# Kernel tuning notes

Hardware: AMD Instinct MI355X
Metric: run time of the kernel (lower is better)

Reference implementation:

```python
import jax, jax.numpy as jnp
from jax import lax


D_MODEL = 2048
BATCH = 4
SEQ = 4096
DEPTH = 4

D_MIX = D_MODEL
CHUNK = 128
SGU_WIDTH = D_MIX // 4
SGU_GROUPS = 4
SGU_GROUP_DIM = SGU_WIDTH // SGU_GROUPS
HGRN_WIDTH = D_MIX // 4
HGRN_HEADS = 4
HGRN_HEAD_DIM = HGRN_WIDTH // HGRN_HEADS
MLA_HEADS = 8
MLA_V_DIM = (D_MIX - SGU_WIDTH - HGRN_WIDTH) // MLA_HEADS
MLA_NOPE_DIM = 128
MLA_ROPE_DIM = 64
MLA_QK_DIM = MLA_NOPE_DIM + MLA_ROPE_DIM
Q_LORA_RANK = D_MODEL // 4
KV_LORA_RANK = D_MODEL // 4
ROPE_THETA = 10000.0
ATTN_BLOCK = 128
N_GROUPS = 4
EXPERTS_PER_GROUP = 8
N_EXPERTS = N_GROUPS * EXPERTS_PER_GROUP
TOP_K = 2
D_EXPERT = D_MODEL // 4
MOE_BLOCK = 128
NORM_EPS = 1e-5
DEEPNORM_ALPHA = (2 * DEPTH) ** 0.25
DEEPNORM_BETA = (8 * DEPTH) ** -0.25
IN_SPLITS = (SGU_WIDTH, SGU_WIDTH, HGRN_WIDTH, HGRN_WIDTH, HGRN_WIDTH, HGRN_WIDTH, Q_LORA_RANK, KV_LORA_RANK, MLA_ROPE_DIM)
D_IN = SGU_WIDTH * 2 + HGRN_WIDTH * 4 + Q_LORA_RANK + KV_LORA_RANK + MLA_ROPE_DIM


def _split_points():
    pts, acc = [], 0
    for w in IN_SPLITS[:-1]:
        acc += w
        pts.append(acc)
    return pts


def layer_norm(x, g, b):
    xf = x.astype(jnp.float32)
    mu = jnp.mean(xf, axis=-1, keepdims=True)
    var = jnp.mean(jnp.square(xf - mu), axis=-1, keepdims=True)
    return ((xf - mu) * lax.rsqrt(var + NORM_EPS) * g.astype(jnp.float32) + b.astype(jnp.float32)).astype(x.dtype)


def rms_norm(x, g):
    xf = x.astype(jnp.float32)
    ms = jnp.mean(jnp.square(xf), axis=-1, keepdims=True)
    return (xf * lax.rsqrt(ms + NORM_EPS) * g.astype(jnp.float32)).astype(x.dtype)


def rope_tables(positions):
    inv = 1.0 / (ROPE_THETA ** (jnp.arange(0, MLA_ROPE_DIM, 2, dtype=jnp.float32) / MLA_ROPE_DIM))
    ang = positions.astype(jnp.float32)[..., None] * inv
    return jnp.cos(ang), jnp.sin(ang)


def apply_rope(x, cos, sin):
    x1, x2 = jnp.split(x.astype(jnp.float32), 2, axis=-1)
    return jnp.concatenate([x1 * cos - x2 * sin, x2 * cos + x1 * sin], axis=-1).astype(x.dtype)


def chunked_spatial_gating(u, v, ln_g, ln_b, ws, bs):
    B, S, _ = u.shape
    nc = S // CHUNK
    v = layer_norm(v, ln_g, ln_b).reshape(B, nc, CHUNK, SGU_GROUPS, SGU_GROUP_DIM)
    causal = jnp.tril(jnp.ones((CHUNK, CHUNK), dtype=bool))
    ws = jnp.where(causal[None], ws, jnp.zeros_like(ws))
    mixed = jnp.einsum('gts,bcsgd->bctgd', ws, v) + bs.T[:, :, None]
    return u * mixed.reshape(B, S, SGU_WIDTH).astype(u.dtype)


def _to_chunks(t):
    B, S, H, D = t.shape
    return t.reshape(B, S // CHUNK, CHUNK, H, D).transpose(1, 0, 3, 2, 4)


def gated_chunk_recurrence(q, k, v, log_f):
    B, S, H, K = q.shape
    V = v.shape[-1]
    causal = jnp.tril(jnp.ones((CHUNK, CHUNK), dtype=bool))

    def step(state, inp):
        qc, kc, vc, gc = inp
        G = jnp.cumsum(gc, axis=2)
        diff = G[:, :, :, None, :] - G[:, :, None, :, :]
        decay = jnp.exp(jnp.where(causal[None, None, :, :, None], diff, -jnp.inf))
        A = jnp.einsum('bhtk,bhtsk,bhsk->bhts', qc, decay, kc)
        o = jnp.einsum('bhts,bhsv->bhtv', A, vc) + jnp.einsum('bhtk,bhkv->bhtv', qc * jnp.exp(G), state)
        G_last = G[:, :, -1:, :]
        new_state = jnp.exp(G_last[:, :, 0, :])[..., None] * state + jnp.einsum('bhsk,bhsv->bhkv', kc * jnp.exp(G_last - G), vc)
        return new_state, o

    init = jnp.zeros((B, H, K, V), jnp.float32)
    _, o = lax.scan(step, init, (_to_chunks(q), _to_chunks(k), _to_chunks(v), _to_chunks(log_f)))
    return o.transpose(1, 0, 3, 2, 4).reshape(B, S, H, V)


def hgrn2_mixer(q_in, f_in, i_in, g_in, lb, norm_g):
    B, S, _ = q_in.shape
    H, K = HGRN_HEADS, HGRN_HEAD_DIM
    q = jax.nn.silu(q_in.astype(jnp.float32))
    fx = f_in.astype(jnp.float32)
    lb = lb.astype(jnp.float32)
    log_f = jnp.logaddexp(jnp.log(lb), jnp.log1p(-lb) + jax.nn.log_sigmoid(fx))
    k = (1.0 - lb) * jax.nn.sigmoid(-fx)
    v = i_in.astype(jnp.float32)
    heads = lambda t: t.reshape(B, S, H, K)
    o = gated_chunk_recurrence(heads(q), heads(k), heads(v), heads(log_f))
    o = rms_norm(o, norm_g.reshape(H, K)).reshape(B, S, HGRN_WIDTH)
    return (o * jax.nn.silu(g_in.astype(jnp.float32))).astype(q_in.dtype)


def causal_block_attention(q, k, v):
    B, S, H, DQK = q.shape
    nq = S // ATTN_BLOCK
    scale = DQK ** -0.5
    qb = q.reshape(B, nq, ATTN_BLOCK, H, DQK).transpose(1, 0, 2, 3, 4)
    key_pos = jnp.arange(S)

    def one_block(args):
        q_blk, blk = args
        s = jnp.einsum('bqhd,bkhd->bhqk', q_blk, k).astype(jnp.float32) * scale
        q_pos = blk * ATTN_BLOCK + jnp.arange(ATTN_BLOCK)
        s = jnp.where(key_pos[None, :] <= q_pos[:, None], s, -jnp.inf)
        p = jax.nn.softmax(s, axis=-1).astype(v.dtype)
        return jnp.einsum('bhqk,bkhd->bqhd', p, v)

    o = lax.map(one_block, (qb, jnp.arange(nq)))
    return o.transpose(1, 0, 2, 3, 4).reshape(B, S, H, v.shape[-1])


def mla_mixer(c_q, c_kv, k_rope, qn_g, w_uq, kvn_g, w_ukv, cos, sin):
    B, S, _ = c_q.shape
    q = (rms_norm(c_q, qn_g) @ w_uq).reshape(B, S, MLA_HEADS, MLA_QK_DIM)
    q_nope, q_rope = q[..., :MLA_NOPE_DIM], q[..., MLA_NOPE_DIM:]
    q_rope = apply_rope(q_rope, cos[:, :, None, :], sin[:, :, None, :])
    kv = (rms_norm(c_kv, kvn_g) @ w_ukv).reshape(B, S, MLA_HEADS, MLA_NOPE_DIM + MLA_V_DIM)
    k_nope, v = kv[..., :MLA_NOPE_DIM], kv[..., MLA_NOPE_DIM:]
    k_rope = apply_rope(k_rope, cos, sin)
    q = jnp.concatenate([q_nope, q_rope], axis=-1)
    k = jnp.concatenate([k_nope, jnp.broadcast_to(k_rope[:, :, None, :], (B, S, MLA_HEADS, MLA_ROPE_DIM))], axis=-1)
    o = causal_block_attention(q, k, v)
    return o.reshape(B, S, MLA_HEADS * MLA_V_DIM)


def hierarchical_moe(x, wg_r, bg_r, we_r, be_r, w_gate, w_up, w_down):
    B, S, D = x.shape
    N = B * S
    xt = x.reshape(N, D)
    group_prob = jax.nn.softmax((xt @ wg_r + bg_r).astype(jnp.float32), axis=-1)
    g_val, g_idx = lax.top_k(group_prob, 1)
    exp_logits = (xt @ we_r + be_r).astype(jnp.float32).reshape(N, N_GROUPS, EXPERTS_PER_GROUP)
    in_group = exp_logits[jnp.arange(N), g_idx[:, 0]]
    e_val, e_idx = lax.top_k(in_group, TOP_K)
    gates = g_val * jax.nn.softmax(e_val, axis=-1)
    experts = g_idx * EXPERTS_PER_GROUP + e_idx
    NK = N * TOP_K
    flat_e = experts.reshape(NK)
    flat_tok = jnp.repeat(jnp.arange(N, dtype=jnp.int32), TOP_K)
    flat_g = gates.reshape(NK)
    order = jnp.argsort(flat_e)
    se = flat_e[order]
    counts = jnp.bincount(flat_e, length=N_EXPERTS)
    padded = ((counts + MOE_BLOCK - 1) // MOE_BLOCK) * MOE_BLOCK
    pad_end = jnp.cumsum(padded)
    pad_start = pad_end - padded
    raw_start = jnp.cumsum(counts) - counts
    dest = pad_start[se] + jnp.arange(NK) - raw_start[se]
    P = ((NK + MOE_BLOCK - 1) // MOE_BLOCK) * MOE_BLOCK + N_EXPERTS * MOE_BLOCK
    nb = P // MOE_BLOCK
    slot_tok = jnp.full((P,), N, dtype=jnp.int32).at[dest].set(flat_tok[order])
    slot_gate = jnp.zeros((P,), jnp.float32).at[dest].set(flat_g[order])
    blk_exp = jnp.minimum(jnp.searchsorted(pad_end, jnp.arange(nb) * MOE_BLOCK, side='right'), N_EXPERTS - 1)
    x_pad = jnp.concatenate([xt, jnp.zeros((1, D), xt.dtype)], axis=0)
    xs = x_pad[slot_tok].reshape(nb, MOE_BLOCK, D)

    def run_block(args):
        xb, e = args
        h = jax.nn.silu(xb @ w_gate[e]) * (xb @ w_up[e])
        return h @ w_down[e]

    ys = lax.map(run_block, (xs, blk_exp)).reshape(P, D)
    out = jnp.zeros((N + 1, D), x.dtype).at[slot_tok].add(ys * slot_gate[:, None].astype(ys.dtype))
    return out[:N].reshape(B, S, D)


def setup_inputs(seed: int = 0) -> dict:
    key = jax.random.key(seed)
    ks = jax.random.split(key, 26)
    f32 = jnp.float32
    L = DEPTH

    def nrm(k, shape, scale):
        return jax.random.normal(k, shape, f32) * scale

    x = nrm(ks[0], (BATCH, SEQ, D_MODEL), 1.0)
    offset = jax.random.randint(ks[1], (BATCH, 1), 0, 1024, dtype=jnp.int32)
    positions = offset + jnp.arange(SEQ, dtype=jnp.int32)[None, :]
    return {
        'x': x,
        'positions': positions,
        'w_in': nrm(ks[2], (L, D_MODEL, D_IN), D_MODEL ** -0.5),
        'sgu_ln_g': 1.0 + nrm(ks[3], (L, SGU_WIDTH), 0.02),
        'sgu_ln_b': nrm(ks[4], (L, SGU_WIDTH), 0.02),
        'sgu_ws': nrm(ks[5], (L, SGU_GROUPS, CHUNK, CHUNK), CHUNK ** -0.5),
        'sgu_b': 1.0 + nrm(ks[6], (L, SGU_GROUPS, CHUNK), 0.1),
        'hgrn_lb_logits': nrm(ks[7], (L, HGRN_WIDTH), 1.0),
        'hgrn_norm_g': 1.0 + nrm(ks[8], (L, HGRN_WIDTH), 0.02),
        'mla_qn_g': 1.0 + nrm(ks[9], (L, Q_LORA_RANK), 0.02),
        'mla_w_uq': nrm(ks[10], (L, Q_LORA_RANK, MLA_HEADS * MLA_QK_DIM), Q_LORA_RANK ** -0.5),
        'mla_kvn_g': 1.0 + nrm(ks[11], (L, KV_LORA_RANK), 0.02),
        'mla_w_ukv': nrm(ks[12], (L, KV_LORA_RANK, MLA_HEADS * (MLA_NOPE_DIM + MLA_V_DIM)), KV_LORA_RANK ** -0.5),
        'w_out': nrm(ks[13], (L, D_MIX, D_MODEL), DEEPNORM_BETA * D_MIX ** -0.5),
        'ln1_g': 1.0 + nrm(ks[14], (L, D_MODEL), 0.02),
        'ln1_b': nrm(ks[15], (L, D_MODEL), 0.02),
        'router_group_w': nrm(ks[16], (L, D_MODEL, N_GROUPS), D_MODEL ** -0.5),
        'router_group_b': nrm(ks[17], (L, N_GROUPS), 0.01),
        'router_expert_w': nrm(ks[18], (L, D_MODEL, N_EXPERTS), D_MODEL ** -0.5),
        'router_expert_b': nrm(ks[19], (L, N_EXPERTS), 0.01),
        'expert_w_gate': nrm(ks[20], (L, N_EXPERTS, D_MODEL, D_EXPERT), D_MODEL ** -0.5),
        'expert_w_up': nrm(ks[21], (L, N_EXPERTS, D_MODEL, D_EXPERT), DEEPNORM_BETA * D_MODEL ** -0.5),
        'expert_w_down': nrm(ks[22], (L, N_EXPERTS, D_EXPERT, D_MODEL), DEEPNORM_BETA * D_EXPERT ** -0.5),
        'ln2_g': 1.0 + nrm(ks[23], (L, D_MODEL), 0.02),
        'ln2_b': nrm(ks[24], (L, D_MODEL), 0.02),
    }


def reference(x, positions, w_in, sgu_ln_g, sgu_ln_b, sgu_ws, sgu_b, hgrn_lb_logits, hgrn_norm_g, mla_qn_g, mla_w_uq, mla_kvn_g, mla_w_ukv, w_out, ln1_g, ln1_b, router_group_w, router_group_b, router_expert_w, router_expert_b, expert_w_gate, expert_w_up, expert_w_down, ln2_g, ln2_b):
    cos, sin = rope_tables(positions)
    lb_cum = jnp.cumsum(jax.nn.softmax(hgrn_lb_logits.astype(jnp.float32), axis=0), axis=0)
    lower_bounds = lb_cum - lb_cum[0:1]
    split_points = _split_points()
    for l in range(DEPTH):
        h = x @ w_in[l]
        a_u, a_v, b_q, b_f, b_i, b_g, c_q, c_kv, c_kr = jnp.split(h, split_points, axis=-1)
        y_a = chunked_spatial_gating(jax.nn.gelu(a_u), jax.nn.gelu(a_v), sgu_ln_g[l], sgu_ln_b[l], sgu_ws[l], sgu_b[l])
        y_b = hgrn2_mixer(b_q, b_f, b_i, b_g, lower_bounds[l], hgrn_norm_g[l])
        y_c = mla_mixer(c_q, c_kv, c_kr, mla_qn_g[l], mla_w_uq[l], mla_kvn_g[l], mla_w_ukv[l], cos, sin)
        mix = jnp.concatenate([y_a, y_b.astype(y_a.dtype), y_c.astype(y_a.dtype)], axis=-1) @ w_out[l]
        x = layer_norm(DEEPNORM_ALPHA * x + mix, ln1_g[l], ln1_b[l])
        ffn = hierarchical_moe(x, router_group_w[l], router_group_b[l], router_expert_w[l], router_expert_b[l], expert_w_gate[l], expert_w_up[l], expert_w_down[l])
        x = layer_norm(DEEPNORM_ALPHA * x + ffn, ln2_g[l], ln2_b[l])
    return x
```

## Files before the change

### kernel.hip

```cpp
#include <hip/hip_runtime.h>
#include <cstdio>
#include <cstdint>

#define DI __device__ __forceinline__
#define LAS __attribute__((address_space(3)))
typedef unsigned short bf16_t;
typedef short bf16x8 __attribute__((ext_vector_type(8)));
typedef short s16x4 __attribute__((ext_vector_type(4)));
typedef float f32x2 __attribute__((ext_vector_type(2)));
typedef float f32x4 __attribute__((ext_vector_type(4)));
typedef float f32x16 __attribute__((ext_vector_type(16)));
typedef unsigned u32x2 __attribute__((ext_vector_type(2)));
typedef unsigned u32x4 __attribute__((ext_vector_type(4)));
typedef __bf16 bf2_t __attribute__((ext_vector_type(2)));

constexpr int DM = 2048, BATCH = 4, SEQ = 4096, NT = BATCH * SEQ, DEPTH = 4;
constexpr int DIN = 4160, DIN_MAIN = 4096;
constexpr int NEXP = 32, DEXP = 512;
constexpr int MAXSLOT = 40960;
constexpr float ALPHA = 1.681792830507429f;
constexpr float EPS = 1e-5f;
constexpr float QSCALE = 0.07216878364870323f * 1.4426950408889634f;

constexpr size_t MiB = 1u << 20;
constexpr size_t al(size_t x) { return (x + MiB - 1) / MiB * MiB; }
constexpr size_t WS_CTL = 0, CTL_BYTES = 1 * MiB;
constexpr size_t WS_WIN = WS_CTL + CTL_BYTES;
constexpr size_t WS_WUQ = WS_WIN + al((size_t)DEPTH * DIN * DM * 2);
constexpr size_t WS_WUK = WS_WUQ + al((size_t)DEPTH * 1536 * 512 * 2);
constexpr size_t WS_WUV = WS_WUK + al((size_t)DEPTH * 1024 * 512 * 2);
constexpr size_t WS_WOUT = WS_WUV + al((size_t)DEPTH * 1024 * 512 * 2);
constexpr size_t WS_WGU = WS_WOUT + al((size_t)DEPTH * DM * DM * 2);
constexpr size_t WS_WD = WS_WGU + al((size_t)DEPTH * NEXP * 1024 * DM * 2);
constexpr size_t WS_SGUW = WS_WD + al((size_t)DEPTH * NEXP * DM * DEXP * 2);
constexpr size_t WS_ROUTW = WS_SGUW + al((size_t)DEPTH * 4 * 128 * 128 * 2);
constexpr size_t WS_ROUTC = WS_ROUTW + al((size_t)DEPTH * 48 * DM * 4);
constexpr size_t WS_LB = WS_ROUTC + MiB;
constexpr size_t WS_COS = WS_LB + MiB;
constexpr size_t WS_XB = WS_COS + al((size_t)NT * 64 * 4);
constexpr size_t WS_Y = WS_XB + al((size_t)NT * DM * 2);
constexpr size_t WS_X1B = WS_Y + al((size_t)NT * DM * 4);
constexpr size_t WS_HB = WS_X1B + al((size_t)NT * DM * 2);
constexpr size_t WS_LOGF = WS_HB + al((size_t)NT * 4096 * 2);
constexpr size_t WS_KR = WS_LOGF + al((size_t)NT * 512 * 4);
constexpr size_t WS_SSQ = WS_KR + al((size_t)NT * 64 * 2);
constexpr size_t WS_Q = WS_SSQ + al((size_t)NT * 16 * 4);
constexpr size_t WS_KN = WS_Q + al((size_t)NT * 1536 * 2);
constexpr size_t WS_VT = WS_KN + al((size_t)NT * 1024 * 2);
constexpr size_t WS_OH = WS_VT + al((size_t)NT * 1024 * 2);
constexpr size_t WS_CAT = WS_OH + al((size_t)NT * 512 * 4);
constexpr size_t WS_ROUTE = WS_CAT + al((size_t)NT * DM * 2);
constexpr size_t WS_TOK = WS_ROUTE + al((size_t)NT * 8 * 4);
constexpr size_t WS_HM = WS_TOK + al((size_t)NEXP * NT * 4);
constexpr size_t WS_YB = WS_HM + al((size_t)MAXSLOT * DEXP * 2);
constexpr size_t WS_END = WS_YB + al((size_t)MAXSLOT * DM * 2);

constexpr int CW_TMO = 0;
constexpr int CW_CNT = 1024;
constexpr int CW_BAR = 8192;

constexpr int MOE_LDS_OFF = 159744;
constexpr int LDS_BYTES = 163840;
constexpr int NTHR = 512;

DI unsigned pk2(float lo, float hi) { bf2_t b = __builtin_convertvector((f32x2){lo, hi}, bf2_t); return __builtin_bit_cast(unsigned, b); }
DI bf16_t f2bf(float f) { return (bf16_t)(pk2(f, 0.f) & 0xffffu); }
DI float bflo(unsigned u) { return __uint_as_float(u << 16); }
DI float bfhi(unsigned u) { return __uint_as_float(u & 0xffff0000u); }
DI float bf2f(bf16_t h) { return __uint_as_float((unsigned)h << 16); }
DI float wave_sum(float v) {
#pragma unroll
    for (int o = 1; o < 64; o <<= 1) v += __shfl_xor(v, o);
    return v;
}
DI int otid() { int t = (int)threadIdx.x; asm volatile("" : "+v"(t)); return t; }
DI float rcp_(float x) { return __builtin_amdgcn_rcpf(x); }
DI float rsq_(float x) { return __builtin_amdgcn_rsqf(x); }
DI float sigmoidf_(float x) { return rcp_(1.0f + __expf(-x)); }
DI float siluf_(float x) { return x * rcp_(1.0f + __expf(-x)); }
DI float geluf_(float x) { const float u = 1.5957691216057308f * (x + 0.044715f * x * x * x); return x * rcp_(1.0f + __expf(-u)); }

struct Params {
    const float* in[25];
    float* out;
    unsigned char* ws;
    int layer;
    int pad;
};
DI unsigned char* ows(const Params& p) { __attribute__((address_space(1))) unsigned char* w = (__attribute__((address_space(1))) unsigned char*)p.ws; asm volatile("" : "+s"(w)); return (unsigned char*)w; }

namespace g8 {
constexpr int BM = 256, BK = 64, HALF = 128, HTB = HALF * BK * 2, STAGE_BYTES = 8 * HTB, NXCD = 8, WGM = 8;
DI int lds_byte(int r, int c) { const int st = (r >> 4) * 2 + (c >> 5), rr = r & 15, cc = c & 31, ob = rr * 64 + cc * 2; return st * 1024 + (ob ^ (((ob >> 9) & 1) << 5)); }
DI void stage_rc(int b, int& R, int& C) { const int st = b / 1024, sb = b % 1024, swz = sb ^ (((sb >> 9) & 1) << 5); R = (st >> 1) * 16 + swz / 64; C = (st & 1) * 32 + (swz % 64) / 2; }
DI int perm32(int rho) { const int n = rho >> 4, i = rho & 15; return 8 * (i >> 2) + 4 * n + (i & 3); }

struct Unit { const char* a; const char* b; int pm, pn, x0, x1; };

struct StaticSched {
    const char* A; const char* Bt; int lda, ldb, nM, nN, nwg, G, c;
    DI void init(const void* A_, const void* Bt_, int M, int N, int lda_, int ldb_, int G_, int c_) { A = (const char*)A_; Bt = (const char*)Bt_; lda = lda_; ldb = ldb_; nM = M / BM; nN = N / BM; nwg = nM * nN; G = G_; c = c_; }
    DI bool next(int i, Unit& u) const {
        const long L = (long)i * G + c; if (L >= nwg) return false;
        int wgid = (int)L; { const int q = nwg / NXCD, r = nwg % NXCD, xcd = wgid % NXCD, off = wgid / NXCD; wgid = (xcd < r ? xcd * (q + 1) : r * (q + 1) + (xcd - r) * q) + off; }
        const int nig = WGM * nN, gid = wgid / nig, fm = gid * WGM, gsz = (nM - fm) < WGM ? (nM - fm) : WGM;
        u.pm = fm + ((wgid % nig) % gsz); u.pn = (wgid % nig) / gsz; u.x0 = 0; u.x1 = 0;
        u.a = A + (size_t)u.pm * BM * lda * 2; u.b = Bt + (size_t)u.pn * BM * ldb * 2; return true;
    }
    DI int tok(const Unit&, int) const { return 0; }
};

template <class Epi, class Sched, bool GATHER>
DI void gemm_phase(LAS unsigned char* lds, const int K, const int lda, const int ldb, const Sched& S, const Epi& E) {
    const int tid = otid(), wid = __builtin_amdgcn_readfirstlane(tid >> 6), lane = tid & 63, wr = wid >> 2, wc = wid & 3, fr = lane & 15, fq = lane >> 4;
    const int nt = K / BK;
    unsigned voffA[2], voffB[2]; int RA[2], CA[2];
#pragma unroll
    for (int i = 0; i < 2; ++i) { int R, C; stage_rc(tid * 16 + i * 8192, R, C); const int Rb = Epi::PERM ? ((R & ~31) + perm32(R & 31)) : R;
        voffA[i] = (unsigned)(R * lda + C) * 2u; voffB[i] = (unsigned)(Rb * ldb + C) * 2u; RA[i] = R; CA[i] = C; }
    const size_t kstep = (size_t)(BK * 2);
    const size_t hstepA = (size_t)HALF * lda * 2, hstep = (size_t)HALF * ldb * 2;
    const unsigned ldsw = (unsigned)wid * 1024u;
    const int aoff = lds_byte(wr * 64 + fr, fq * 8), boff = lds_byte(wc * 32 + fr, fq * 8);
    unsigned gC[2][2], gN[2][2], g2[2][2];
#define G8_SA(b, h) (((b) * 2 + (h)) * HTB)
#define G8_SB(b, h) ((4 + (b) * 2 + (h)) * HTB)
#define G8_DMA(bufoff, ptr, _i) __builtin_amdgcn_global_load_lds((const unsigned*)(ptr), (LAS unsigned*)(lds + (bufoff) + ldsw + (_i) * 8192), 16, 0, 0)
#define G8_STAGE_B(bufoff, gbase) do { _Pragma("unroll") for (int _i = 0; _i < 2; ++_i) G8_DMA(bufoff, (const char*)(gbase) + voffB[_i], _i); } while (0)
#define G8_STAGE_A(bufoff, gbase, h, GO) do { _Pragma("unroll") for (int _i = 0; _i < 2; ++_i) { \
        if constexpr (GATHER) G8_DMA(bufoff, (const char*)(gbase) + GO[h][_i], _i); else G8_DMA(bufoff, (const char*)(gbase) + (h) * hstepA + voffA[_i], _i); } } while (0)
#define G8_LDA(dst, b, h) do { _Pragma("unroll") for (int m = 0; m < 4; ++m) _Pragma("unroll") for (int k = 0; k < 2; ++k) dst[m][k] = *(const LAS bf16x8*)(lds + G8_SA(b, h) + aoff + m * 2048 + k * 1024); } while (0)
#define G8_LDB(dst, b, h) do { _Pragma("unroll") for (int n = 0; n < 2; ++n) _Pragma("unroll") for (int k = 0; k < 2; ++k) dst[n][k] = *(const LAS bf16x8*)(lds + G8_SB(b, h) + boff + n * 2048 + k * 1024); } while (0)
#define G8_MMA(ai, bj, At, Bt) do { __builtin_amdgcn_s_setprio(1); _Pragma("unroll") for (int m = 0; m < 4; ++m) _Pragma("unroll") for (int n = 0; n < 2; ++n) _Pragma("unroll") for (int k = 0; k < 2; ++k) \
        acc[ai][bj][m][n] = __builtin_amdgcn_mfma_f32_16x16x32_bf16(Bt[n][k], At[m][k], acc[ai][bj][m][n], 0, 0, 0); __builtin_amdgcn_s_setprio(0); } while (0)
#define G8_WAIT_V(n) asm volatile("s_waitcnt vmcnt(" #n ")" ::: "memory")
#define G8_WAIT_L(n) asm volatile("s_waitcnt lgkmcnt(" #n ")" ::: "memory")
#define G8_BAR __builtin_amdgcn_s_barrier()
#define G8_SCHED __builtin_amdgcn_sched_barrier(0)
#define G8_GOFF(dst, u) do { if constexpr (GATHER) { _Pragma("unroll") for (int _h = 0; _h < 2; ++_h) _Pragma("unroll") for (int _i = 0; _i < 2; ++_i) \
        dst[_h][_i] = (unsigned)(S.tok(u, _h * HALF + RA[_i]) * lda + CA[_i]) * 2u; } } while (0)
    Unit cur, nxt; int ui = 0;
    if (!S.next(0, cur)) return;
    f32x4 acc[2][2][4][2];
#pragma unroll
    for (int a = 0; a < 2; ++a)
#pragma unroll
        for (int b = 0; b < 2; ++b)
#pragma unroll
            for (int m = 0; m < 4; ++m)
#pragma unroll
                for (int n = 0; n < 2; ++n) acc[a][b][m][n] = (f32x4){0.f, 0.f, 0.f, 0.f};
    bf16x8 At[4][2], B0[2][2], B1[2][2];
    const char* cA = cur.a; const char* cB = cur.b;
#pragma unroll
    for (int h = 0; h < 2; ++h)
#pragma unroll
        for (int i = 0; i < 2; ++i) { gC[h][i] = 0u; gN[h][i] = 0u; g2[h][i] = 0u; }
    G8_GOFF(gC, cur);
    G8_STAGE_B(G8_SB(0, 0), cB); G8_STAGE_B(G8_SB(0, 1), cB + hstep); G8_STAGE_A(G8_SA(0, 0), cA, 0, gC); G8_STAGE_A(G8_SA(0, 1), cA, 1, gC);
    if (wr == 1) G8_BAR;
    G8_WAIT_V(2); G8_BAR;
    G8_STAGE_B(G8_SB(1, 0), cB + kstep); G8_STAGE_A(G8_SA(1, 0), cA + kstep, 0, gC); G8_STAGE_B(G8_SB(1, 1), cB + hstep + kstep);
    G8_WAIT_V(6); G8_BAR;
    for (;;) {
        const bool has_next = S.next(ui + 1, nxt);
        const char* nA = has_next ? nxt.a : cA; const char* nB = has_next ? nxt.b : cB;
        if constexpr (GATHER) { if (has_next) { G8_GOFF(gN, nxt); } else {
#pragma unroll
            for (int h = 0; h < 2; ++h)
#pragma unroll
                for (int i = 0; i < 2; ++i) gN[h][i] = gC[h][i]; } }
        for (int t = 0; t < nt; t += 2) {
            const bool last = (t == nt - 2);
            const char* a1 = cA + (size_t)(t + 1) * kstep;
            const char* a2 = last ? nA : cA + (size_t)(t + 2) * kstep; const char* b2 = last ? nB : cB + (size_t)(t + 2) * kstep;
            const char* a3 = a2 + kstep; const char* b3 = b2 + kstep;
            if constexpr (GATHER) {
#pragma unroll
                for (int h = 0; h < 2; ++h)
#pragma unroll
                    for (int i = 0; i < 2; ++i) g2[h][i] = last ? gN[h][i] : gC[h][i]; }
            G8_LDB(B0, 0, 0); G8_LDB(B1, 0, 1); G8_SCHED; G8_LDA(At, 0, 0); G8_STAGE_A(G8_SA(1, 1), a1, 1, gC);
            G8_WAIT_V(8); G8_WAIT_L(0); G8_BAR; G8_MMA(0, 0, At, B0); G8_MMA(0, 1, At, B1); G8_BAR; G8_SCHED;
            G8_LDA(At, 0, 1); G8_STAGE_B(G8_SB(0, 0), b2); G8_STAGE_B(G8_SB(0, 1), b2 + hstep); G8_STAGE_A(G8_SA(0, 0), a2, 0, g2);
            G8_WAIT_V(8); G8_WAIT_L(0); G8_BAR; G8_MMA(1, 0, At, B0); G8_MMA(1, 1, At, B1); G8_BAR; G8_SCHED;
            G8_LDB(B0, 1, 0); G8_LDB(B1, 1, 1); G8_SCHED; G8_LDA(At, 1, 0); G8_STAGE_A(G8_SA(0, 1), a2, 1, g2);
            G8_WAIT_V(8); G8_WAIT_L(0); G8_BAR; G8_MMA(0, 0, At, B0); G8_MMA(0, 1, At, B1); G8_BAR; G8_SCHED;
            G8_LDA(At, 1, 1); G8_STAGE_B(G8_SB(1, 0), b3); G8_STAGE_B(G8_SB(1, 1), b3 + hstep); G8_STAGE_A(G8_SA(1, 0), a3, 0, g2);
            G8_WAIT_V(8); G8_WAIT_L(0); G8_BAR; G8_MMA(1, 0, At, B0); G8_MMA(1, 1, At, B1); G8_BAR; G8_SCHED;
        }
        if (wr == 0) G8_BAR;
        E(acc, cur, wr, wc, fr, fq);
        if (!has_next) break;
#pragma unroll
        for (int a = 0; a < 2; ++a)
#pragma unroll
            for (int b = 0; b < 2; ++b)
#pragma unroll
                for (int m = 0; m < 4; ++m)
#pragma unroll
                    for (int n = 0; n < 2; ++n) acc[a][b][m][n] = (f32x4){0.f, 0.f, 0.f, 0.f};
        cur = nxt; cA = nA; cB = nB; ++ui;
        if constexpr (GATHER) {
#pragma unroll
            for (int h = 0; h < 2; ++h)
#pragma unroll
                for (int i = 0; i < 2; ++i) gC[h][i] = gN[h][i]; }
        if (wr == 1) G8_BAR;
    }
    G8_WAIT_V(0);
    G8_BAR;
#undef G8_SA
#undef G8_SB
#undef G8_DMA
#undef G8_STAGE_A
#undef G8_STAGE_B
#undef G8_LDA
#undef G8_LDB
#undef G8_MMA
#undef G8_WAIT_V
#undef G8_WAIT_L
#undef G8_BAR
#undef G8_SCHED
#undef G8_GOFF
}
}

enum { I_X = 0, I_POS, I_WIN, I_SGU_LNG, I_SGU_LNB, I_SGU_WS, I_SGU_B, I_LBLOG, I_HNORM, I_QNG, I_WUQ, I_KVNG, I_WUKV, I_WOUT, I_LN1G, I_LN1B,
       I_RGW, I_RGB, I_REW, I_REB, I_EWG, I_EWU, I_EWD, I_LN2G, I_LN2B };

enum { TK_WIN = 0, TK_WUQ, TK_WUKV, TK_WOUT, TK_GATE, TK_UP, TK_DOWN };
DI void transpose_item(const float* W, int K, int N, int kind, bf16_t* dst0, bf16_t* dst1, const float* sc, LAS float* scr, int item, int lane) {
    const int nblk = N / 32, kb = item / nblk, nb = item % nblk, k0 = 64 * kb, n0 = 32 * nb;
#pragma unroll 8
    for (int i = 0; i < 32; ++i) { const int kk = 2 * i + (lane >> 5); scr[kk * 33 + (lane & 31)] = W[(size_t)(k0 + kk) * N + n0 + (lane & 31)]; }
    asm volatile("s_waitcnt lgkmcnt(0)" ::: "memory");
    const int c = lane & 7;
    float s8[8];
#pragma unroll
    for (int i = 0; i < 8; ++i) s8[i] = sc ? sc[k0 + 8 * c + i] : 1.0f;
#pragma unroll
    for (int j = 0; j < 4; ++j) {
        const int nl = (lane >> 3) + 8 * j, n = n0 + nl; const LAS float* s = scr + (8 * c) * 33 + nl;
        u32x4 o; o.x = pk2(s[0 * 33] * s8[0], s[1 * 33] * s8[1]); o.y = pk2(s[2 * 33] * s8[2], s[3 * 33] * s8[3]); o.z = pk2(s[4 * 33] * s8[4], s[5 * 33] * s8[5]); o.w = pk2(s[6 * 33] * s8[6], s[7 * 33] * s8[7]);
        bf16_t* d = dst0; int row = n;
        if (kind == TK_WIN) { if (n >= 4096) { const int jj = n - 4096; row = 4096 + 2 * (jj & 31) + (jj >> 5); } }
        else if (kind == TK_WUQ) { const int h = n / 192, cc = n % 192; if (cc >= 128) { const int jj = cc - 128; row = h * 192 + 128 + 2 * (jj & 31) + (jj >> 5); } }
        else if (kind == TK_WUKV) { const int h = n >> 8, cc = n & 255; if (cc < 128) row = h * 128 + cc; else { d = dst1; row = h * 128 + cc - 128; } }
        else if (kind == TK_GATE) row = (n >> 7) * 256 + (n & 127);
        else if (kind == TK_UP) row = (n >> 7) * 256 + 128 + (n & 127);
        *(u32x4*)(d + (size_t)row * K + k0 + 8 * c) = o;
    }
    asm volatile("s_waitcnt lgkmcnt(0)" ::: "memory");
}

DI void phase_prologue(const Params& p, LAS unsigned char* lds, int bid, int G) {
    const int tid = otid(), lane = tid & 63, wave = tid >> 6;
    unsigned char* ws = ows(p);
    LAS float* scr = (LAS float*)(lds + wave * 16384);
    const int gw = bid * 8 + wave, NGW = G * 8;
    constexpr int IT_WIN = 32 * 130, IT_WUQ = 8 * 48, IT_WUKV = 8 * 64, IT_WOUT = 32 * 64, IT_E = 512, IT_LAYER = IT_WIN + IT_WUQ + IT_WUKV + IT_WOUT + NEXP * 3 * IT_E;
    for (int it = gw; it < DEPTH * IT_LAYER; it += NGW) {
        const int l = it / IT_LAYER; int r = it % IT_LAYER;
        if (r < IT_WIN) { transpose_item(p.in[I_WIN] + (size_t)l * DM * DIN, DM, DIN, TK_WIN, (bf16_t*)(ws + WS_WIN) + (size_t)l * DIN * DM, nullptr, nullptr, scr, r, lane); continue; } r -= IT_WIN;
        if (r < IT_WUQ) { transpose_item(p.in[I_WUQ] + (size_t)l * 512 * 1536, 512, 1536, TK_WUQ, (bf16_t*)(ws + WS_WUQ) + (size_t)l * 1536 * 512, nullptr, p.in[I_QNG] + l * 512, scr, r, lane); continue; } r -= IT_WUQ;
        if (r < IT_WUKV) { transpose_item(p.in[I_WUKV] + (size_t)l * 512 * 2048, 512, 2048, TK_WUKV, (bf16_t*)(ws + WS_WUK) + (size_t)l * 1024 * 512, (bf16_t*)(ws + WS_WUV) + (size_t)l * 1024 * 512, p.in[I_KVNG] + l * 512, scr, r, lane); continue; } r -= IT_WUKV;
        if (r < IT_WOUT) { transpose_item(p.in[I_WOUT] + (size_t)l * DM * DM, DM, DM, TK_WOUT, (bf16_t*)(ws + WS_WOUT) + (size_t)l * DM * DM, nullptr, nullptr, scr, r, lane); continue; } r -= IT_WOUT;
        const int e = r / (3 * IT_E), r2 = r % (3 * IT_E), ty = r2 / IT_E, r3 = r2 % IT_E; const size_t le = (size_t)l * NEXP + e;
        if (ty == 0) transpose_item(p.in[I_EWG] + le * DM * DEXP, DM, DEXP, TK_GATE, (bf16_t*)(ws + WS_WGU) + le * 1024 * DM, nullptr, nullptr, scr, r3, lane);
        else if (ty == 1) transpose_item(p.in[I_EWU] + le * DM * DEXP, DM, DEXP, TK_UP, (bf16_t*)(ws + WS_WGU) + le * 1024 * DM, nullptr, nullptr, scr, r3, lane);
        else transpose_item(p.in[I_EWD] + le * DEXP * DM, DEXP, DM, TK_DOWN, (bf16_t*)(ws + WS_WD) + le * DM * DEXP, nullptr, nullptr, scr, r3, lane);
    }
    const int gt = bid * NTHR + tid, NG = G * NTHR;
    {
        const f32x4* x4 = (const f32x4*)p.in[I_X]; u32x2* xb = (u32x2*)(ws + WS_XB);
        for (int i = gt; i < NT * DM / 4; i += NG) { const f32x4 v = x4[i]; xb[i] = (u32x2){pk2(v.x, v.y), pk2(v.z, v.w)}; }
    }
    {
        float* cs = (float*)(ws + WS_COS); const int* pos = (const int*)p.in[I_POS];
        for (int i = gt; i < NT * 32; i += NG) {
            const int tok = i >> 5, j = i & 31;
            const float inv = 1.0f / powf(10000.0f, (float)(2 * j) / 64.0f);
            const float ang = (float)pos[tok] * inv;
            const double a = (double)ang; const double k = rint(a * 0.15915494309189535); const double rr = a - k * 6.283185307179586476925;
            const float rf = (float)rr;
            cs[i] = cosf(rf); cs[NT * 32 + i] = sinf(rf);
        }
    }
    {
        float* lb = (float*)(ws + WS_LB); const float* lg = p.in[I_LBLOG];
        for (int c = gt; c < 512; c += NG) {
            float v[DEPTH], mx = -3.0e38f;
            for (int l = 0; l < DEPTH; ++l) { v[l] = lg[l * 512 + c]; mx = fmaxf(mx, v[l]); }
            float s = 0.f; for (int l = 0; l < DEPTH; ++l) { v[l] = expf(v[l] - mx); s += v[l]; }
            float cum = 0.f, first = 0.f;
            for (int l = 0; l < DEPTH; ++l) { cum += v[l] / s; if (l == 0) first = cum; lb[l * 512 + c] = cum - first; }
        }
    }
    {
        bf16_t* o = (bf16_t*)(ws + WS_SGUW); const float* w = p.in[I_SGU_WS];
        for (int i = gt; i < DEPTH * 4 * 128 * 128; i += NG) { const int s = i & 127, t = (i >> 7) & 127; o[i] = f2bf(s <= t ? w[i] : 0.f); }
    }
    {
        float* rw = (float*)(ws + WS_ROUTW);
        for (int i = gt; i < DEPTH * 48 * DM; i += NG) {
            const int k = i % DM, n = (i / DM) % 48, l = i / (DM * 48);
            float w = 0.f;
            if (n < 4) w = p.in[I_RGW][((size_t)l * DM + k) * 4 + n]; else if (n < 36) w = p.in[I_REW][((size_t)l * DM + k) * 32 + (n - 4)];
            rw[i] = w * p.in[I_LN1G][l * DM + k];
        }
        float* rc = (float*)(ws + WS_ROUTC);
        for (int it = gw; it < DEPTH * 48; it += NGW) {
            const int l = it / 48, n = it % 48; float s1 = 0.f, s0 = 0.f;
            if (n < 36) for (int k = lane; k < DM; k += 64) {
                const float w = (n < 4) ? p.in[I_RGW][((size_t)l * DM + k) * 4 + n] : p.in[I_REW][((size_t)l * DM + k) * 32 + (n - 4)];
                s1 += w * p.in[I_LN1G][l * DM + k]; s0 += w * p.in[I_LN1B][l * DM + k]; }
            s1 = wave_sum(s1); s0 = wave_sum(s0);
            if (lane == 0) { const float bias = (n < 4) ? p.in[I_RGB][l * 4 + n] : (n < 36 ? p.in[I_REB][l * 32 + n - 4] : 0.f); rc[(l * 2 + 0) * 48 + n] = s0 + bias; rc[(l * 2 + 1) * 48 + n] = s1; }
        }
    }
}

struct EpiInProj {
    static constexpr bool PERM = true;
    bf16_t* HB; float* LOGF; float* SSQ; const float* lb;
    template <int KIND> DI void run(const f32x4 (&acc)[2][2][4][2], const g8::Unit& u, int wr, int wc, int fr, int fq) const {
        const int row0 = u.pm * 256 + wr * 64 + fr, col0 = u.pn * 256 + wc * 32 + 8 * fq;
        float lbv[2][8];
        if constexpr (KIND == 2) {
#pragma unroll
            for (int bj = 0; bj < 2; ++bj)
#pragma unroll
                for (int i = 0; i < 8; ++i) lbv[bj][i] = lb[col0 - 1536 + bj * 128 + i];
        }
#pragma unroll
        for (int ai = 0; ai < 2; ++ai)
#pragma unroll
            for (int m = 0; m < 4; ++m) {
                const int row = row0 + ai * 128 + m * 16; float ssq = 0.f;
#pragma unroll
                for (int bj = 0; bj < 2; ++bj) {
                    float v[8];
#pragma unroll
                    for (int i = 0; i < 4; ++i) { v[i] = acc[ai][bj][m][0][i]; v[4 + i] = acc[ai][bj][m][1][i]; }
                    const int col = col0 + bj * 128;
                    if constexpr (KIND == 0) {
#pragma unroll
                        for (int i = 0; i < 8; ++i) v[i] = geluf_(v[i]);
                    } else if constexpr (KIND == 1) {
#pragma unroll
                        for (int i = 0; i < 8; ++i) v[i] = siluf_(v[i]);
                    } else if constexpr (KIND == 2) {
                        float lf[8];
#pragma unroll
                        for (int i = 0; i < 8; ++i) { const float e = __expf(v[i]), l_ = lbv[bj][i];
                            const float f = l_ + (1.0f - l_) * rcp_(1.0f + __expf(-v[i]));
                            lf[i] = logf(f); v[i] = (1.0f - l_) * rcp_(1.0f + e); }
                        float* lp = LOGF + (size_t)row * 512 + (col - 1536);
                        *(f32x4*)lp = (f32x4){lf[0], lf[1], lf[2], lf[3]}; *(f32x4*)(lp + 4) = (f32x4){lf[4], lf[5], lf[6], lf[7]};
                    } else if constexpr (KIND == 4) {
#pragma unroll
                        for (int i = 0; i < 8; ++i) ssq += v[i] * v[i];
                    }
                    u32x4 w; w.x = pk2(v[0], v[1]); w.y = pk2(v[2], v[3]); w.z = pk2(v[4], v[5]); w.w = pk2(v[6], v[7]);
                    *(u32x4*)(HB + (size_t)row * 4096 + col) = w;
                }
                if constexpr (KIND == 4) {
                    ssq += __shfl_xor(ssq, 16); ssq += __shfl_xor(ssq, 32);
                    if (fq == 0) SSQ[(size_t)row * 16 + (u.pn - 12) * 4 + wc] = ssq;
                }
            }
    }
    DI void operator()(const f32x4 (&acc)[2][2][4][2], const g8::Unit& u, int wr, int wc, int fr, int fq) const {
        const int pn = u.pn;
        if (pn < 4) run<0>(acc, u, wr, wc, fr, fq);
        else if (pn < 6) run<1>(acc, u, wr, wc, fr, fq);
        else if (pn < 8) run<2>(acc, u, wr, wc, fr, fq);
        else if (pn < 10) run<3>(acc, u, wr, wc, fr, fq);
        else if (pn < 12) run<1>(acc, u, wr, wc, fr, fq);
        else run<4>(acc, u, wr, wc, fr, fq);
    }
};
DI void phase_inproj(const Params& p, LAS unsigned char* lds, int bid, int G, int l) {
    unsigned char* ws = ows(p);
    g8::StaticSched S; S.init(ws + WS_XB, (bf16_t*)(ws + WS_WIN) + (size_t)l * DIN * DM, NT, DIN_MAIN, DM, DM, G, bid);
    EpiInProj E{(bf16_t*)(ws + WS_HB), (float*)(ws + WS_LOGF), (float*)(ws + WS_SSQ), (const float*)(ws + WS_LB) + l * 512};
    g8::gemm_phase<EpiInProj, g8::StaticSched, false>(lds, DM, DM, DM, S, E);
}

DI void phase_krope(const Params& p, int bid, int G, int l) {
    unsigned char* ws = ows(p);
    const int tid = otid(), lane = tid & 63, wave = tid >> 6, fr = lane & 15, fq = lane >> 4;
    const bf16_t* X = (const bf16_t*)(ws + WS_XB); const bf16_t* W = (const bf16_t*)(ws + WS_WIN) + ((size_t)l * DIN + 4096) * DM;
    const float* cs = (const float*)(ws + WS_COS); bf16_t* KR = (bf16_t*)(ws + WS_KR);
    for (int task = bid * 8 + wave; task < NT / 16; task += G * 8) {
        const int r0 = task * 16;
        f32x4 acc[4];
#pragma unroll
        for (int n = 0; n < 4; ++n) acc[n] = (f32x4){0.f, 0.f, 0.f, 0.f};
        const bf16_t* ap = X + (size_t)(r0 + fr) * DM + 8 * fq;
        const bf16_t* bp = W + (size_t)fr * DM + 8 * fq;
#pragma unroll 4
        for (int s = 0; s < DM / 32; ++s) {
            const bf16x8 a = *(const bf16x8*)(ap + 32 * s);
#pragma unroll
            for (int n = 0; n < 4; ++n) { const bf16x8 b = *(const bf16x8*)(bp + (size_t)(16 * n) * DM + 32 * s); acc[n] = __builtin_amdgcn_mfma_f32_16x16x32_bf16(a, b, acc[n], 0, 0, 0); }
        }
#pragma unroll
        for (int n = 0; n < 4; ++n)
#pragma unroll
            for (int i = 0; i < 4; ++i) {
                const int row = r0 + 4 * fq + i, col = 16 * n + fr, j = col >> 1;
                const float v = acc[n][i], o = __shfl_xor(v, 1);
                const float c = cs[(size_t)row * 32 + j], s = cs[(size_t)NT * 32 + (size_t)row * 32 + j];
                const float y = (col & 1) ? (v * c + o * s) : (v * c - o * s);
                KR[(size_t)row * 64 + col] = f2bf(y);
            }
    }
}

DI void phase_sgu(const Params& p, LAS unsigned char* lds, int bid, int G, int l) {
    unsigned char* ws = ows(p);
    const int tid = otid(), lane = tid & 63, wave = tid >> 6, fr = lane & 15, fq = lane >> 4;
    const bf16_t* HB = (const bf16_t*)(ws + WS_HB); bf16_t* CAT = (bf16_t*)(ws + WS_CAT);
    const bf16_t* SW = (const bf16_t*)(ws + WS_SGUW) + (size_t)l * 4 * 128 * 128;
    const float* lng = p.in[I_SGU_LNG] + l * 512; const float* lnb = p.in[I_SGU_LNB] + l * 512; const float* sb = p.in[I_SGU_B] + l * 512;
    constexpr int TS = 272;
    LAS unsigned char* T = lds;
    for (int unit = bid; unit < 128 * 4; unit += G) {
        const int ci = unit >> 2, g = unit & 3, rbase = ci * 128;
        __syncthreads();
        for (int rr = 0; rr < 16; ++rr) {
            const int s = wave * 16 + rr, row = rbase + s;
            const u32x4 raw = *(const u32x4*)(HB + (size_t)row * 4096 + 512 + 8 * lane);
            float v[8] = {bflo(raw.x), bfhi(raw.x), bflo(raw.y), bfhi(raw.y), bflo(raw.z), bfhi(raw.z), bflo(raw.w), bfhi(raw.w)};
            float sm = 0.f;
#pragma unroll
            for (int i = 0; i < 8; ++i) sm += v[i];
            const float mean = wave_sum(sm) * (1.0f / 512.0f);
            float sq = 0.f;
#pragma unroll
            for (int i = 0; i < 8; ++i) { v[i] -= mean; sq += v[i] * v[i]; }
            const float rstd = rsq_(wave_sum(sq) * (1.0f / 512.0f) + EPS);
            if ((lane >> 4) == g) {
#pragma unroll
                for (int i = 0; i < 8; ++i) { const int c = 8 * lane + i, d = c & 127; const float y = v[i] * rstd * lng[c] + lnb[c];
                    *(LAS bf16_t*)(T + d * TS + s * 2) = f2bf(y); }
            }
        }
        __syncthreads();
        f32x4 acc[8];
#pragma unroll
        for (int n = 0; n < 8; ++n) acc[n] = (f32x4){0.f, 0.f, 0.f, 0.f};
        const bf16_t* wp = SW + ((size_t)g * 128 + wave * 16 + fr) * 128 + 8 * fq;
        const int ksmax = wave >> 1;
        for (int ks = 0; ks <= ksmax; ++ks) {
            const bf16x8 a = *(const bf16x8*)(wp + 32 * ks);
#pragma unroll
            for (int n = 0; n < 8; ++n) { const bf16x8 b = *(const LAS bf16x8*)(T + (16 * n + fr) * TS + (32 * ks + 8 * fq) * 2); acc[n] = __builtin_amdgcn_mfma_f32_16x16x32_bf16(a, b, acc[n], 0, 0, 0); }
        }
#pragma unroll
        for (int i = 0; i < 4; ++i) {
            const int t = wave * 16 + 4 * fq + i, row = rbase + t; const float bias = sb[g * 128 + t];
#pragma unroll
            for (int n = 0; n < 8; ++n) { const int c = g * 128 + 16 * n + fr; const float uu = bf2f(HB[(size_t)row * 4096 + c]);
                CAT[(size_t)row * DM + c] = f2bf(uu * (acc[n][i] + bias)); }
        }
    }
}

constexpr int HQ_OFF = 0, HK_OFF = 17408, HG_OFF = 34816, HKD_OFF = 52224, HV_OFF = 70656, HP_OFF = 89088, HSEG_OFF = 98304, HDL_OFF = 102400, HSS_OFF = 102912;
constexpr int HS_T = 272, HS_S = 144;
DI void hgrn_stream_unit(const bf16_t* HB, const float* LOGF, const float* ng, bf16_t* CAT, LAS unsigned char* lds, int b, int h, int cfull, int cend) {
    const int tid = otid(), lane = tid & 63, wave = __builtin_amdgcn_readfirstlane(tid >> 6), fr = lane & 15, fq = lane >> 4;
    const int kp = lane, seg = wave;
    f32x4 S[8];
#pragma unroll
    for (int a = 0; a < 8; ++a) S[a] = (f32x4){0.f, 0.f, 0.f, 0.f};
    __syncthreads();
    if (tid < 128) { const int t = (tid < 64) ? (tid >> 2) : 32 + ((tid - 64) >> 2), s0 = ((tid < 64) ? 16 : 48) + 4 * (tid & 3);
        *(LAS u32x2*)(lds + HP_OFF + t * HS_S + s0 * 2) = (u32x2){0u, 0u}; }
#define HG_BAR() do { asm volatile("s_waitcnt lgkmcnt(0)" ::: "memory"); __builtin_amdgcn_s_barrier(); asm volatile("" ::: "memory"); } while (0)
    f32x2 lf[8]; unsigned qr[8], kr[8], vr[8];
    const size_t rowb = (size_t)b * SEQ;
#define HG_LOAD(c) do { _Pragma("unroll") for (int i = 0; i < 8; ++i) { const size_t row = rowb + (c) * 64 + 8 * seg + i; \
        lf[i] = *(const f32x2*)(LOGF + row * 512 + h * 128 + 2 * kp); const bf16_t* hp = HB + row * 4096 + h * 128 + 2 * kp; \
        qr[i] = *(const unsigned*)(hp + 1024); kr[i] = *(const unsigned*)(hp + 1536); vr[i] = *(const unsigned*)(hp + 2048); } } while (0)
    HG_LOAD(0);
    for (int c = 0; c < cend; ++c) {
        const bool full = c >= cfull;
        { float c0 = 0.f, c1 = 0.f;
#pragma unroll
          for (int i = 0; i < 8; ++i) { c0 += lf[i].x; c1 += lf[i].y; lf[i].x = c0; lf[i].y = c1; }
          *(LAS f32x2*)(lds + HSEG_OFF + (seg * 128 + 2 * kp) * 4) = (f32x2){c0, c1}; }
        HG_BAR();
        { f32x2 off = {0.f, 0.f}, R = {0.f, 0.f}, GL = {0.f, 0.f};
#pragma unroll
          for (int j = 0; j < 8; ++j) { const f32x2 tj = *(const LAS f32x2*)(lds + HSEG_OFF + (j * 128 + 2 * kp) * 4); if (j < seg) off += tj; if (j < 4) R += tj; GL += tj; }
          const f32x2 eR = {__expf(R.x), __expf(R.y)}, eGR = {__expf(GL.x - R.x), __expf(GL.y - R.y)};
          float kd0[8], kd1[8];
#pragma unroll
          for (int i = 0; i < 8; ++i) {
              const int t = 8 * seg + i; const float g0 = off.x + lf[i].x, g1 = off.y + lf[i].y;
              const float e10 = __expf(g0 - R.x), e11 = __expf(g1 - R.y), e20 = __expf(R.x - g0), e21 = __expf(R.y - g1), e30 = e10 * eR.x, e31 = e11 * eR.y, e40 = e20 * eGR.x, e41 = e21 * eGR.y;
              const float q0 = bflo(qr[i]), q1 = bfhi(qr[i]), k0 = bflo(kr[i]), k1 = bfhi(kr[i]);
              if (full) {
              *(LAS unsigned*)(lds + HQ_OFF + t * HS_T + kp * 4) = pk2(q0 * e10, q1 * e11);
              *(LAS unsigned*)(lds + HK_OFF + t * HS_T + kp * 4) = pk2(k0 * e20, k1 * e21);
              *(LAS unsigned*)(lds + HG_OFF + t * HS_T + kp * 4) = pk2(q0 * e30, q1 * e31); }
              kd0[i] = k0 * e40; kd1[i] = k1 * e41;
          }
          *(LAS u32x4*)(lds + HKD_OFF + (2 * kp) * HS_S + 16 * seg) = (u32x4){pk2(kd0[0], kd0[1]), pk2(kd0[2], kd0[3]), pk2(kd0[4], kd0[5]), pk2(kd0[6], kd0[7])};
          *(LAS u32x4*)(lds + HKD_OFF + (2 * kp + 1) * HS_S + 16 * seg) = (u32x4){pk2(kd1[0], kd1[1]), pk2(kd1[2], kd1[3]), pk2(kd1[4], kd1[5]), pk2(kd1[6], kd1[7])};
          u32x4 v0, v1;
          v0.x = (vr[0] & 0xffffu) | (vr[1] << 16); v0.y = (vr[2] & 0xffffu) | (vr[3] << 16); v0.z = (vr[4] & 0xffffu) | (vr[5] << 16); v0.w = (vr[6] & 0xffffu) | (vr[7] << 16);
          v1.x = (vr[0] >> 16) | (vr[1] & 0xffff0000u); v1.y = (vr[2] >> 16) | (vr[3] & 0xffff0000u); v1.z = (vr[4] >> 16) | (vr[5] & 0xffff0000u); v1.w = (vr[6] >> 16) | (vr[7] & 0xffff0000u);
          *(LAS u32x4*)(lds + HV_OFF + (2 * kp) * HS_S + 16 * seg) = v0;
          *(LAS u32x4*)(lds + HV_OFF + (2 * kp + 1) * HS_S + 16 * seg) = v1;
          if (seg == 0) *(LAS f32x2*)(lds + HDL_OFF + 2 * kp * 4) = (f32x2){__expf(GL.x), __expf(GL.y)};
        }
        if (c + 1 < cend) HG_LOAD(c + 1);
        u32x4 gsr[2] = {(u32x4){0u, 0u, 0u, 0u}, (u32x4){0u, 0u, 0u, 0u}};
        if (full) {
#pragma unroll
        for (int jj = 0; jj < 2; ++jj) gsr[jj] = *(const u32x4*)(HB + (rowb + c * 64 + (lane >> 1) + 32 * jj) * 4096 + 2560 + h * 128 + 16 * wave + 8 * (lane & 1));
        }
        HG_BAR();
        if (full) {
        for (int rep = 0; rep < 2; ++rep) {
            const int idx = wave + 8 * rep; if (idx >= 10) break;
            const int a = (int)((0x3221110000ULL >> (4 * idx)) & 0xf), bt = (int)((0x3323213210ULL >> (4 * idx)) & 0xf);
            f32x4 pacc = {0.f, 0.f, 0.f, 0.f};
#pragma unroll
            for (int ks = 0; ks < 4; ++ks) {
                const bf16x8 af = *(const LAS bf16x8*)(lds + HK_OFF + (16 * a + fr) * HS_T + (32 * ks + 8 * fq) * 2);
                const bf16x8 bf = *(const LAS bf16x8*)(lds + HQ_OFF + (16 * bt + fr) * HS_T + (32 * ks + 8 * fq) * 2);
                pacc = __builtin_amdgcn_mfma_f32_16x16x32_bf16(af, bf, pacc, 0, 0, 0);
            }
            const int t = 16 * bt + fr, s0 = 16 * a + 4 * fq;
#pragma unroll
            for (int i = 0; i < 4; ++i) if (s0 + i > t) pacc[i] = 0.f;
            *(LAS u32x2*)(lds + HP_OFF + t * HS_S + s0 * 2) = (u32x2){pk2(pacc[0], pacc[1]), pk2(pacc[2], pacc[3])};
        }
        HG_BAR();
        }
        f32x4 o[4];
#pragma unroll
        for (int bt = 0; bt < 4; ++bt) o[bt] = (f32x4){0.f, 0.f, 0.f, 0.f};
        {
            bf16x8 sf[4];
#pragma unroll
            for (int a2 = 0; a2 < 4; ++a2) { const u32x4 w = {pk2(S[2 * a2][0], S[2 * a2][1]), pk2(S[2 * a2][2], S[2 * a2][3]), pk2(S[2 * a2 + 1][0], S[2 * a2 + 1][1]), pk2(S[2 * a2 + 1][2], S[2 * a2 + 1][3])}; sf[a2] = __builtin_bit_cast(bf16x8, w); }
            bf16x8 vf[2];
#pragma unroll
            for (int ss = 0; ss < 2; ++ss) vf[ss] = *(const LAS bf16x8*)(lds + HV_OFF + (16 * wave + fr) * HS_S + (32 * ss + 8 * fq) * 2);
            if (full) {
#pragma unroll
            for (int bt = 0; bt < 4; ++bt) {
                f32x4 acc = {0.f, 0.f, 0.f, 0.f};
#pragma unroll
                for (int ss = 0; ss < 2; ++ss) if (32 * ss <= 16 * bt + 15) {
                    const bf16x8 pf = *(const LAS bf16x8*)(lds + HP_OFF + (16 * bt + fr) * HS_S + (32 * ss + 8 * fq) * 2);
                    acc = __builtin_amdgcn_mfma_f32_16x16x32_bf16(pf, vf[ss], acc, 0, 0, 0);
                }
#pragma unroll
                for (int a2 = 0; a2 < 4; ++a2) {
                    const LAS unsigned char* gp = lds + HG_OFF + (16 * bt + fr) * HS_T + (32 * a2 + 4 * fq) * 2;
                    const u32x2 lo = *(const LAS u32x2*)gp, hi = *(const LAS u32x2*)(gp + 32);
                    const u32x4 w = {lo.x, lo.y, hi.x, hi.y};
                    acc = __builtin_amdgcn_mfma_f32_16x16x32_bf16(__builtin_bit_cast(bf16x8, w), sf[a2], acc, 0, 0, 0);
                }
                o[bt] = acc;
            }
            }
#pragma unroll
            for (int a = 0; a < 8; ++a) {
                const f32x4 dl = *(const LAS f32x4*)(lds + HDL_OFF + (16 * a + 4 * fq) * 4);
                f32x4 acc = S[a] * dl;
#pragma unroll
                for (int ss = 0; ss < 2; ++ss) {
                    const bf16x8 kf = *(const LAS bf16x8*)(lds + HKD_OFF + (16 * a + fr) * HS_S + (32 * ss + 8 * fq) * 2);
                    acc = __builtin_amdgcn_mfma_f32_16x16x32_bf16(kf, vf[ss], acc, 0, 0, 0);
                }
                S[a] = acc;
            }
        }
        if (!full) continue;
        LAS unsigned char* ot = lds + HQ_OFF + wave * 4096;
#pragma unroll
        for (int bt = 0; bt < 4; ++bt)
#pragma unroll
            for (int i = 0; i < 4; ++i) *(LAS float*)(ot + (16 * bt + 4 * fq + i) * 64 + fr * 4) = o[bt][i];
        asm volatile("s_waitcnt lgkmcnt(0)" ::: "memory");
        f32x4 orow[2][2];
#pragma unroll
        for (int jj = 0; jj < 2; ++jj) {
            const LAS unsigned char* rp = ot + ((lane >> 1) + 32 * jj) * 64 + (lane & 1) * 32;
            orow[jj][0] = *(const LAS f32x4*)rp; orow[jj][1] = *(const LAS f32x4*)(rp + 16);
            const f32x4 a = orow[jj][0], bb = orow[jj][1];
            float q2 = (a.x * a.x + a.y * a.y) + (a.z * a.z + a.w * a.w) + (bb.x * bb.x + bb.y * bb.y) + (bb.z * bb.z + bb.w * bb.w);
            q2 += __shfl_xor(q2, 1);
            if ((lane & 1) == 0) *(LAS float*)(lds + HSS_OFF + (((lane >> 1) + 32 * jj) * 8 + wave) * 4) = q2;
        }
        HG_BAR();
        {
            const int v0 = h * 128 + 16 * wave + 8 * (lane & 1);
            const f32x4 gn0 = *(const f32x4*)(ng + v0), gn1 = *(const f32x4*)(ng + v0 + 4);
#pragma unroll
            for (int jj = 0; jj < 2; ++jj) {
                const int t = (lane >> 1) + 32 * jj;
                const LAS float* sp = (const LAS float*)(lds + HSS_OFF + t * 32);
                const f32x4 s0 = *(const LAS f32x4*)sp, s1 = *(const LAS f32x4*)(sp + 4);
                const float ssum = (s0.x + s0.y) + (s0.z + s0.w) + (s1.x + s1.y) + (s1.z + s1.w);
                const float rstd = rsq_(ssum * (1.0f / 128.0f) + EPS);
                const u32x4 g = gsr[jj];
                const f32x4 y0 = orow[jj][0] * rstd * gn0 * (f32x4){bflo(g.x), bfhi(g.x), bflo(g.y), bfhi(g.y)};
                const f32x4 y1 = orow[jj][1] * rstd * gn1 * (f32x4){bflo(g.z), bfhi(g.z), bflo(g.w), bfhi(g.w)};
                *(u32x4*)(CAT + (rowb + c * 64 + t) * DM + 512 + v0) = (u32x4){pk2(y0.x, y0.y), pk2(y0.z, y0.w), pk2(y1.x, y1.y), pk2(y1.z, y1.w)};
            }
        }
    }
#undef HG_LOAD
}

DI float rstd_from_ssq(const float* SSQ, int row, int which) {
    const f32x4 a = *(const f32x4*)(SSQ + (size_t)row * 16 + which * 8), b = *(const f32x4*)(SSQ + (size_t)row * 16 + which * 8 + 4);
    const float s = (a.x + a.y) + (a.z + a.w) + (b.x + b.y) + (b.z + b.w);
    return rsq_(s * (1.0f / 512.0f) + EPS);
}
struct EpiQ {
    static constexpr bool PERM = true;
    bf16_t* Q; const float* SSQ; const float* cs;
    DI void operator()(const f32x4 (&acc)[2][2][4][2], const g8::Unit& u, int wr, int wc, int fr, int fq) const {
        const int row0 = u.pm * 256 + wr * 64 + fr, col0 = u.pn * 256 + wc * 32 + 8 * fq;
#pragma unroll
        for (int ai = 0; ai < 2; ++ai)
#pragma unroll
            for (int m = 0; m < 4; ++m) {
                const int row = row0 + ai * 128 + m * 16; const float sc = rstd_from_ssq(SSQ, row, 0) * QSCALE;
#pragma unroll
                for (int bj = 0; bj < 2; ++bj) {
                    const int col = col0 + bj * 128, cc = col % 192;
                    float v[8];
#pragma unroll
                    for (int i = 0; i < 4; ++i) { v[i] = acc[ai][bj][m][0][i] * sc; v[4 + i] = acc[ai][bj][m][1][i] * sc; }
                    if (cc >= 128) {
                        const int j0 = (cc - 128) >> 1;
                        const f32x4 c = *(const f32x4*)(cs + (size_t)row * 32 + j0), s = *(const f32x4*)(cs + (size_t)NT * 32 + (size_t)row * 32 + j0);
#pragma unroll
                        for (int i = 0; i < 4; ++i) { const float x1 = v[2 * i], x2 = v[2 * i + 1]; v[2 * i] = x1 * c[i] - x2 * s[i]; v[2 * i + 1] = x2 * c[i] + x1 * s[i]; }
                    }
                    u32x4 w; w.x = pk2(v[0], v[1]); w.y = pk2(v[2], v[3]); w.z = pk2(v[4], v[5]); w.w = pk2(v[6], v[7]);
                    *(u32x4*)(Q + (size_t)row * 1536 + col) = w;
                }
            }
    }
};
struct EpiK {
    static constexpr bool PERM = true;
    bf16_t* KN; const float* SSQ;
    DI void operator()(const f32x4 (&acc)[2][2][4][2], const g8::Unit& u, int wr, int wc, int fr, int fq) const {
        const int row0 = u.pm * 256 + wr * 64 + fr, col0 = u.pn * 256 + wc * 32 + 8 * fq;
#pragma unroll
        for (int ai = 0; ai < 2; ++ai)
#pragma unroll
            for (int m = 0; m < 4; ++m) {
                const int row = row0 + ai * 128 + m * 16; const float sc = rstd_from_ssq(SSQ, row, 1);
#pragma unroll
                for (int bj = 0; bj < 2; ++bj) {
                    const f32x4 v0 = acc[ai][bj][m][0] * sc, v1 = acc[ai][bj][m][1] * sc;
                    u32x4 w; w.x = pk2(v0[0], v0[1]); w.y = pk2(v0[2], v0[3]); w.z = pk2(v1[0], v1[1]); w.w = pk2(v1[2], v1[3]);
                    *(u32x4*)(KN + (size_t)row * 1024 + col0 + bj * 128) = w;
                }
            }
    }
};
struct EpiVT {
    static constexpr bool PERM = true;
    bf16_t* VT; const float* SSQ;
    DI void operator()(const f32x4 (&acc)[2][2][4][2], const g8::Unit& u, int wr, int wc, int fr, int fq) const {
        const int row0 = u.pm * 256 + wr * 64 + fr, col0 = u.pn * 256 + wc * 32 + 8 * fq;
        float sc[2][8];
#pragma unroll
        for (int bj = 0; bj < 2; ++bj)
#pragma unroll
            for (int i = 0; i < 8; ++i) sc[bj][i] = rstd_from_ssq(SSQ, col0 + bj * 128 + i, 1);
#pragma unroll
        for (int ai = 0; ai < 2; ++ai)
#pragma unroll
            for (int m = 0; m < 4; ++m) {
                const int row = row0 + ai * 128 + m * 16, h = row >> 7, d = row & 127;
#pragma unroll
                for (int bj = 0; bj < 2; ++bj) {
                    const int tok = col0 + bj * 128, b = tok >> 12, s = tok & 4095;
                    const f32x4 a0 = acc[ai][bj][m][0], a1 = acc[ai][bj][m][1];
                    u32x4 w; w.x = pk2(a0[0] * sc[bj][0], a0[1] * sc[bj][1]); w.y = pk2(a0[2] * sc[bj][2], a0[3] * sc[bj][3]);
                    w.z = pk2(a1[0] * sc[bj][4], a1[1] * sc[bj][5]); w.w = pk2(a1[2] * sc[bj][6], a1[3] * sc[bj][7]);
                    *(u32x4*)(VT + ((size_t)((b * 8 + h) * 128 + d)) * SEQ + s) = w;
                }
            }
    }
};
DI void phase_mla_proj(const Params& p, LAS unsigned char* lds, int bid, int G, int l) {
    unsigned char* ws = ows(p);
    const float* SSQ = (const float*)(ws + WS_SSQ); const bf16_t* HB = (const bf16_t*)(ws + WS_HB);
    {
        g8::StaticSched S; S.init(HB + 3072, (const bf16_t*)(ws + WS_WUQ) + (size_t)l * 1536 * 512, NT, 1536, 4096, 512, G, bid);
        EpiQ E{(bf16_t*)(ws + WS_Q), SSQ, (const float*)(ws + WS_COS)};
        g8::gemm_phase<EpiQ, g8::StaticSched, false>(lds, 512, 4096, 512, S, E);
    }
    {
        g8::StaticSched S; S.init(HB + 3584, (const bf16_t*)(ws + WS_WUK) + (size_t)l * 1024 * 512, NT, 1024, 4096, 512, G, bid);
        EpiK E{(bf16_t*)(ws + WS_KN), SSQ};
        g8::gemm_phase<EpiK, g8::StaticSched, false>(lds, 512, 4096, 512, S, E);
    }
    {
        g8::StaticSched S; S.init((const bf16_t*)(ws + WS_WUV) + (size_t)l * 1024 * 512, HB + 3584, 1024, NT, 512, 4096, G, bid);
        EpiVT E{(bf16_t*)(ws + WS_VT), SSQ};
        g8::gemm_phase<EpiVT, g8::StaticSched, false>(lds, 512, 512, 4096, S, E);
    }
}

constexpr int AT_KS = 400, AT_VS = 144;
constexpr int AT_KBUF = 64 * AT_KS, AT_VBUF = 128 * AT_VS;
DI void attn_unit(const bf16_t* Qg, const bf16_t* KNg, const bf16_t* KRg, const bf16_t* VTg, bf16_t* CAT, LAS unsigned char* lds, int b, int h, int qb) {
    const int tid = otid(), lane = tid & 63, wave = __builtin_amdgcn_readfirstlane(tid >> 6), c = lane & 31, hi = lane >> 5;
    const int q0 = qb * 256, qmin = q0 + 32 * wave, qrow = qmin + c, ntile = 4 * (qb + 1), jmax = (qmin + 31) >> 6;
    LAS unsigned char* Kb = lds; LAS unsigned char* Vb = lds + 2 * AT_KBUF;
    bf16x8 qf[12];
    { const bf16_t* qp = Qg + (size_t)(b * SEQ + qrow) * 1536 + h * 192 + 8 * hi;
#pragma unroll
      for (int ks = 0; ks < 12; ++ks) qf[ks] = *(const bf16x8*)(qp + 16 * ks); }
    f32x16 o[4];
#pragma unroll
    for (int d = 0; d < 4; ++d)
#pragma unroll
        for (int r = 0; r < 16; ++r) o[d][r] = 0.f;
    float m_run = -1.0e30f, l_run = 0.f;
    int ksrc_off[3], kdst[3]; bool kfromR[3];
#pragma unroll
    for (int i = 0; i < 3; ++i) { const int id = tid + 512 * i, key = id / 24, cc = id % 24; kdst[i] = key * AT_KS + cc * 16; kfromR[i] = cc >= 16;
        ksrc_off[i] = kfromR[i] ? (key * 64 + 8 * (cc - 16)) : (key * 1024 + h * 128 + 8 * cc); }
    int vsrc_off[2], vdst[2];
#pragma unroll
    for (int i = 0; i < 2; ++i) { const int id = tid + 512 * i, d = id >> 3, cc = id & 7; vdst[i] = d * AT_VS + cc * 16; vsrc_off[i] = d * SEQ + 8 * cc; }
    const bf16_t* KNb = KNg + (size_t)b * SEQ * 1024; const bf16_t* KRb = KRg + (size_t)b * SEQ * 64; const bf16_t* VTb = VTg + (size_t)(b * 8 + h) * 128 * SEQ;
    u32x4 kreg[3], vreg[2];
#define AT_LOAD(j) do { _Pragma("unroll") for (int i = 0; i < 3; ++i) kreg[i] = kfromR[i] ? *(const u32x4*)(KRb + (size_t)(j) * 64 * 64 + ksrc_off[i]) : *(const u32x4*)(KNb + (size_t)(j) * 64 * 1024 + ksrc_off[i]); \
                        _Pragma("unroll") for (int i = 0; i < 2; ++i) vreg[i] = *(const u32x4*)(VTb + (size_t)(j) * 64 + vsrc_off[i]); } while (0)
#define AT_STORE(buf) do { _Pragma("unroll") for (int i = 0; i < 3; ++i) *(LAS u32x4*)(Kb + (buf) * AT_KBUF + kdst[i]) = kreg[i]; \
                           _Pragma("unroll") for (int i = 0; i < 2; ++i) *(LAS u32x4*)(Vb + (buf) * AT_VBUF + vdst[i]) = vreg[i]; } while (0)
    __syncthreads();
    AT_LOAD(0); AT_STORE(0);
    __syncthreads();
    for (int j = 0; j < ntile; ++j) {
        const int buf = j & 1;
        if (j + 1 < ntile) AT_LOAD(j + 1);
        if (j <= jmax) {
            const LAS unsigned char* kb_ = Kb + buf * AT_KBUF + c * AT_KS + 16 * hi;
            f32x16 s0, s1;
#pragma unroll
            for (int r = 0; r < 16; ++r) { s0[r] = 0.f; s1[r] = 0.f; }
#pragma unroll
            for (int ks = 0; ks < 12; ++ks) {
                const bf16x8 a0 = *(const LAS bf16x8*)(kb_ + 32 * ks), a1 = *(const LAS bf16x8*)(kb_ + 32 * AT_KS + 32 * ks);
                s0 = __builtin_amdgcn_mfma_f32_32x32x16_bf16(a0, qf[ks], s0, 0, 0, 0);
                s1 = __builtin_amdgcn_mfma_f32_32x32x16_bf16(a1, qf[ks], s1, 0, 0, 0);
            }
            if (64 * j + 63 > qmin) {
                const int dq = qrow - 64 * j - 4 * hi;
#pragma unroll
                for (int r = 0; r < 16; ++r) { const int kk = (r & 3) + 8 * (r >> 2);
                    if (kk > dq) s0[r] = -__builtin_inff();
                    if (kk + 32 > dq) s1[r] = -__builtin_inff(); }
            }
            float mx = s0[0];
#pragma unroll
            for (int r = 1; r < 16; ++r) mx = fmaxf(mx, s0[r]);
#pragma unroll
            for (int r = 0; r < 16; ++r) mx = fmaxf(mx, s1[r]);
            mx = fmaxf(mx, __shfl_xor(mx, 32));
            const float m_new = fmaxf(m_run, mx), alpha = __builtin_amdgcn_exp2f(m_run - m_new);
            m_run = m_new;
            float ps = 0.f;
#pragma unroll
            for (int r = 0; r < 16; ++r) { s0[r] = __builtin_amdgcn_exp2f(s0[r] - m_new); s1[r] = __builtin_amdgcn_exp2f(s1[r] - m_new); ps += s0[r] + s1[r]; }
            l_run = l_run * alpha + ps;
#pragma unroll
            for (int d = 0; d < 4; ++d)
#pragma unroll
                for (int r = 0; r < 16; ++r) o[d][r] *= alpha;
            bf16x8 pb[4];
#pragma unroll
            for (int s2 = 0; s2 < 2; ++s2) {
                u32x4 w0, w1;
                w0.x = pk2(s0[8 * s2 + 0], s0[8 * s2 + 1]); w0.y = pk2(s0[8 * s2 + 2], s0[8 * s2 + 3]); w0.z = pk2(s0[8 * s2 + 4], s0[8 * s2 + 5]); w0.w = pk2(s0[8 * s2 + 6], s0[8 * s2 + 7]);
                w1.x = pk2(s1[8 * s2 + 0], s1[8 * s2 + 1]); w1.y = pk2(s1[8 * s2 + 2], s1[8 * s2 + 3]); w1.z = pk2(s1[8 * s2 + 4], s1[8 * s2 + 5]); w1.w = pk2(s1[8 * s2 + 6], s1[8 * s2 + 7]);
                pb[s2] = __builtin_bit_cast(bf16x8, w0); pb[2 + s2] = __builtin_bit_cast(bf16x8, w1);
            }
            const LAS unsigned char* vb_ = Vb + buf * AT_VBUF + c * AT_VS + 8 * hi;
#pragma unroll
            for (int d = 0; d < 4; ++d)
#pragma unroll
                for (int kk = 0; kk < 4; ++kk) {
                    const LAS unsigned char* vp = vb_ + d * 32 * AT_VS + kk * 32;
                    const u32x2 lo = *(const LAS u32x2*)vp, hi2 = *(const LAS u32x2*)(vp + 16);
                    const u32x4 av = {lo.x, lo.y, hi2.x, hi2.y};
                    o[d] = __builtin_amdgcn_mfma_f32_32x32x16_bf16(__builtin_bit_cast(bf16x8, av), pb[kk], o[d], 0, 0, 0);
                }
        }
        if (j + 1 < ntile) AT_STORE(buf ^ 1);
        __syncthreads();
    }
#undef AT_LOAD
#undef AT_STORE
    const float l_tot = l_run + __shfl_xor(l_run, 32), inv = 1.0f / l_tot;
    bf16_t* op = CAT + (size_t)(b * SEQ + qrow) * DM + 1024 + h * 128 + 4 * hi;
#pragma unroll
    for (int d = 0; d < 4; ++d)
#pragma unroll
        for (int g = 0; g < 4; ++g) {
            const u32x2 w = {pk2(o[d][4 * g] * inv, o[d][4 * g + 1] * inv), pk2(o[d][4 * g + 2] * inv, o[d][4 * g + 3] * inv)};
            *(u32x2*)(op + 32 * d + 8 * g) = w;
        }
}
constexpr int CW_QUEUE = 4096;
constexpr int QWORD_OFF = MOE_LDS_OFF + 2048;
DI void phase_attn_hgrn(const Params& p, LAS unsigned char* lds, int l) {
    unsigned char* ws = ows(p);
    const bf16_t* Q = (const bf16_t*)(ws + WS_Q); const bf16_t* KN = (const bf16_t*)(ws + WS_KN); const bf16_t* KR = (const bf16_t*)(ws + WS_KR); const bf16_t* VT = (const bf16_t*)(ws + WS_VT);
    const bf16_t* HB = (const bf16_t*)(ws + WS_HB); const float* LOGF = (const float*)(ws + WS_LOGF);
    bf16_t* CAT = (bf16_t*)(ws + WS_CAT);
    unsigned* qh = (unsigned*)(ws + WS_CTL) + CW_QUEUE + l * 8 * 16;
    const int x0 = (int)(__builtin_amdgcn_s_getreg((3 << 11) | 20) & 7u);
    for (int dx = 0; dx < 8; ++dx) {
        const int x = (x0 + dx) & 7;
        for (;;) {
            __syncthreads();
            if (threadIdx.x == 0) *(LAS unsigned*)(lds + QWORD_OFF) = atomicAdd(qh + x * 16, 1u);
            __syncthreads();
            const int idx = (int)*(LAS unsigned*)(lds + QWORD_OFF);
            if (idx >= 68) break;
            if (idx < 4) { const int bh = 2 * x + (idx & 1); if (idx < 2) hgrn_stream_unit(HB, LOGF, p.in[I_HNORM] + l * 512, CAT, lds, bh >> 2, bh & 3, 32, 64);
                           else hgrn_stream_unit(HB, LOGF, p.in[I_HNORM] + l * 512, CAT, lds, bh >> 2, bh & 3, 0, 32); }
            else { const int j = idx - 4, bh = 4 * x + (j & 3), qb = 15 - (j >> 2); attn_unit(Q, KN, KR, VT, CAT, lds, bh >> 3, bh & 7, qb); }
        }
    }
}

struct EpiOut {
    static constexpr bool PERM = false;
    const float* xres; float* Y;
    DI void operator()(const f32x4 (&acc)[2][2][4][2], const g8::Unit& u, int wr, int wc, int fr, int fq) const {
        const int row0 = u.pm * 256 + wr * 64 + fr, col0 = u.pn * 256 + wc * 32 + 4 * fq;
#pragma unroll
        for (int ai = 0; ai < 2; ++ai)
#pragma unroll
            for (int m = 0; m < 4; ++m) {
                const size_t rb = (size_t)(row0 + ai * 128 + m * 16) * DM;
#pragma unroll
                for (int bj = 0; bj < 2; ++bj)
#pragma unroll
                    for (int n = 0; n < 2; ++n) { const int col = col0 + bj * 128 + 16 * n; const f32x4 x = *(const f32x4*)(xres + rb + col); *(f32x4*)(Y + rb + col) = x * ALPHA + acc[ai][bj][m][n]; }
            }
    }
};
DI void phase_outproj(const Params& p, LAS unsigned char* lds, int bid, int G, int l) {
    unsigned char* ws = ows(p);
    g8::StaticSched S; S.init(ws + WS_CAT, (const bf16_t*)(ws + WS_WOUT) + (size_t)l * DM * DM, NT, DM, DM, DM, G, bid);
    EpiOut E{l == 0 ? p.in[I_X] : p.out, (float*)(ws + WS_Y)};
    g8::gemm_phase<EpiOut, g8::StaticSched, false>(lds, DM, DM, DM, S, E);
}

constexpr int L1_RS = 8208;
constexpr int L1_PART = 16 * L1_RS, L1_STAT = L1_PART + 8 * 16 * 48 * 4, L1_LG = L1_STAT + 128;
static_assert(L1_LG + 16 * 48 * 4 <= MOE_LDS_OFF, "ln1 LDS map");
DI void phase_ln1_router(const Params& p, LAS unsigned char* lds, int bid, int G, int l) {
    unsigned char* ws = ows(p);
    const int tid = otid(), lane = tid & 63, wave = __builtin_amdgcn_readfirstlane(tid >> 6), fr = lane & 15, fq = lane >> 4;
    float* Y = (float*)(ws + WS_Y); bf16_t* X1B = (bf16_t*)(ws + WS_X1B);
    const float* RW = (const float*)(ws + WS_ROUTW) + (size_t)l * 48 * DM; const float* rc0 = (const float*)(ws + WS_ROUTC) + (l * 2 + 0) * 48; const float* rc1 = rc0 + 48;
    unsigned* cnt = (unsigned*)(ws + WS_CTL) + CW_CNT + l * 32 * 16;
    int* TOK = (int*)(ws + WS_TOK); int* ROUTE = (int*)(ws + WS_ROUTE);
    const f32x4 gg = *(const f32x4*)(p.in[I_LN1G] + l * DM + 4 * tid), bb = *(const f32x4*)(p.in[I_LN1B] + l * DM + 4 * tid);
    LAS float* PART = (LAS float*)(lds + L1_PART); LAS float* STAT = (LAS float*)(lds + L1_STAT); LAS float* LG = (LAS float*)(lds + L1_LG);
    for (int task = bid; task < NT / 16; task += G) {
        const int r0 = task * 16;
        f32x4 xr[16];
#pragma unroll
        for (int i = 0; i < 16; ++i) xr[i] = *(const f32x4*)(Y + (size_t)(r0 + i) * DM + 4 * tid);
        __syncthreads();
#pragma unroll
        for (int i = 0; i < 16; ++i) *(LAS f32x4*)(lds + i * L1_RS + tid * 16) = xr[i];
        __syncthreads();
#pragma unroll
        for (int rr = 0; rr < 2; ++rr) {
            const int row = 2 * wave + rr; float sm = 0.f, sq = 0.f;
#pragma unroll
            for (int j = 0; j < 8; ++j) { const f32x4 v = *(const LAS f32x4*)(lds + row * L1_RS + (4 * lane + 256 * j) * 4); sm += (v.x + v.y) + (v.z + v.w); sq += (v.x * v.x + v.y * v.y) + (v.z * v.z + v.w * v.w); }
            sm = wave_sum(sm); sq = wave_sum(sq);
            const float mean = sm * (1.0f / DM), var = fmaxf(sq * (1.0f / DM) - mean * mean, 0.f);
            if (lane == 0) { STAT[2 * row] = mean; STAT[2 * row + 1] = rsq_(var + EPS); }
        }
        f32x4 acc[3];
#pragma unroll
        for (int n = 0; n < 3; ++n) acc[n] = (f32x4){0.f, 0.f, 0.f, 0.f};
        const LAS unsigned char* ap = lds + fr * L1_RS + (256 * wave + 4 * fq) * 4;
        const float* wp = RW + (size_t)fr * DM + 256 * wave + 4 * fq;
#pragma unroll 4
        for (int s2 = 0; s2 < 16; ++s2) {
            const f32x4 xa = *(const LAS f32x4*)(ap + 64 * s2);
#pragma unroll
            for (int n = 0; n < 3; ++n) { const f32x4 wb = *(const f32x4*)(wp + (size_t)(16 * n) * DM + 16 * s2);
#pragma unroll
                for (int i = 0; i < 4; ++i) acc[n] = __builtin_amdgcn_mfma_f32_16x16x4f32(xa[i], wb[i], acc[n], 0, 0, 0); }
        }
#pragma unroll
        for (int n = 0; n < 3; ++n)
#pragma unroll
            for (int i = 0; i < 4; ++i) PART[(wave * 16 + 4 * fq + i) * 48 + 16 * n + fr] = acc[n][i];
        __syncthreads();
#pragma unroll
        for (int rep = 0; rep < 2; ++rep) {
            const int pp = tid + 512 * rep;
            if (pp < 768) { const int row = pp / 48, col = pp % 48; float sacc = 0.f;
#pragma unroll
                for (int w = 0; w < 8; ++w) sacc += PART[(w * 16 + row) * 48 + col];
                LG[pp] = STAT[2 * row + 1] * (sacc - STAT[2 * row] * rc1[col]) + rc0[col]; }
        }
        __syncthreads();
        if (tid < 16) {
            const LAS float* L = LG + tid * 48; const int token = r0 + tid;
            float gm = L[0]; int gi = 0;
#pragma unroll
            for (int j = 1; j < 4; ++j) if (L[j] > gm) { gm = L[j]; gi = j; }
            float gs = 0.f;
#pragma unroll
            for (int j = 0; j < 4; ++j) gs += expf(L[j] - gm);
            const float gval = 1.0f / gs;
            const LAS float* E = L + 4 + gi * 8;
            float v1 = E[0]; int i1 = 0;
#pragma unroll
            for (int j = 1; j < 8; ++j) if (E[j] > v1) { v1 = E[j]; i1 = j; }
            float v2 = -3.0e38f; int i2 = 0;
#pragma unroll
            for (int j = 0; j < 8; ++j) if (j != i1 && E[j] > v2) { v2 = E[j]; i2 = j; }
            const float ex = expf(v2 - v1), p1 = 1.0f / (1.0f + ex), p2 = ex / (1.0f + ex);
            const int e0 = gi * 8 + i1, e1 = gi * 8 + i2;
            const int pos0 = (int)atomicAdd(cnt + e0 * 16, 1u), pos1 = (int)atomicAdd(cnt + e1 * 16, 1u);
            TOK[(size_t)e0 * NT + pos0] = token; TOK[(size_t)e1 * NT + pos1] = token;
            int* rp = ROUTE + (size_t)token * 8;
            rp[0] = e0; rp[1] = pos0; rp[2] = e1; rp[3] = pos1; rp[4] = __float_as_int(gval * p1); rp[5] = __float_as_int(gval * p2);
        }
#pragma unroll
        for (int i = 0; i < 16; ++i) {
            const float mean = STAT[2 * i], rstd = STAT[2 * i + 1];
            const f32x4 y = (xr[i] - mean) * rstd * gg + bb;
            *(f32x4*)(Y + (size_t)(r0 + i) * DM + 4 * tid) = y;
            *(u32x2*)(X1B + (size_t)(r0 + i) * DM + 4 * tid) = (u32x2){pk2(y.x, y.y), pk2(y.z, y.w)};
        }
    }
}

DI void moe_tables(const Params& p, LAS unsigned char* lds, int l) {
    LAS int* mc = (LAS int*)(lds + MOE_LDS_OFF); LAS int* mp = mc + 32;
    __syncthreads();
    if (threadIdx.x == 0) {
        const unsigned* cnt = (const unsigned*)(ows(p) + WS_CTL) + CW_CNT + l * 32 * 16; int acc = 0;
        for (int e = 0; e < 32; ++e) { int c = (int)__hip_atomic_load(cnt + e * 16, __ATOMIC_RELAXED, __HIP_MEMORY_SCOPE_AGENT); if (c > NT) c = NT; mc[e] = c; mp[e] = acc; acc += (c + 255) >> 8; }
        mp[32] = acc;
    }
    __syncthreads();
}
template <int NCT_SHIFT> struct MoeSched {
    const char* A; const char* Bt; const int* TOK; LAS const int* mc; LAS const int* mp; size_t bexp, btile, atile; int G, c;
    DI bool next(int i, g8::Unit& u) const {
        const int L = i * G + c, T = mp[32]; if (L >= (T << NCT_SHIFT)) return false;
        const int rt = L >> NCT_SHIFT, ct = L & ((1 << NCT_SHIFT) - 1); int e = 0;
        for (int j = 1; j < 32; ++j) if (mp[j] <= rt) e = j;
        u.pm = rt; u.pn = ct; u.x0 = e; u.x1 = rt - mp[e];
        u.a = A + (size_t)rt * atile; u.b = Bt + (size_t)e * bexp + (size_t)ct * btile; return true;
    }
    DI int tok(const g8::Unit& u, int R) const { const int idx = u.x1 * 256 + R; return idx < mc[u.x0] ? TOK[(size_t)u.x0 * NT + idx] : 0; }
};
struct EpiMoe1 {
    static constexpr bool PERM = true;
    bf16_t* HM;
    DI void operator()(const f32x4 (&acc)[2][2][4][2], const g8::Unit& u, int wr, int wc, int fr, int fq) const {
        const int row0 = u.pm * 256 + wr * 64 + fr, col0 = u.pn * 128 + wc * 32 + 8 * fq;
#pragma unroll
        for (int ai = 0; ai < 2; ++ai)
#pragma unroll
            for (int m = 0; m < 4; ++m) {
                float v[8];
#pragma unroll
                for (int i = 0; i < 4; ++i) { v[i] = siluf_(acc[ai][0][m][0][i]) * acc[ai][1][m][0][i]; v[4 + i] = siluf_(acc[ai][0][m][1][i]) * acc[ai][1][m][1][i]; }
                u32x4 w; w.x = pk2(v[0], v[1]); w.y = pk2(v[2], v[3]); w.z = pk2(v[4], v[5]); w.w = pk2(v[6], v[7]);
                *(u32x4*)(HM + (size_t)(row0 + ai * 128 + m * 16) * DEXP + col0) = w;
            }
    }
};
struct EpiMoe2 {
    static constexpr bool PERM = true;
    bf16_t* YB;
    DI void operator()(const f32x4 (&acc)[2][2][4][2], const g8::Unit& u, int wr, int wc, int fr, int fq) const {
        const int row0 = u.pm * 256 + wr * 64 + fr, col0 = u.pn * 256 + wc * 32 + 8 * fq;
#pragma unroll
        for (int ai = 0; ai < 2; ++ai)
#pragma unroll
            for (int m = 0; m < 4; ++m)
#pragma unroll
                for (int bj = 0; bj < 2; ++bj) {
                    const f32x4 v0 = acc[ai][bj][m][0], v1 = acc[ai][bj][m][1];
                    u32x4 w; w.x = pk2(v0[0], v0[1]); w.y = pk2(v0[2], v0[3]); w.z = pk2(v1[0], v1[1]); w.w = pk2(v1[2], v1[3]);
                    *(u32x4*)(YB + (size_t)(row0 + ai * 128 + m * 16) * DM + col0 + bj * 128) = w;
                }
    }
};
DI void phase_moe1(const Params& p, LAS unsigned char* lds, int bid, int G, int l) {
    unsigned char* ws = ows(p);
    moe_tables(p, lds, l);
    MoeSched<2> S{(const char*)(ws + WS_X1B), (const char*)(ws + WS_WGU) + (size_t)l * NEXP * 1024 * DM * 2, (const int*)(ws + WS_TOK), (LAS const int*)(lds + MOE_LDS_OFF), (LAS const int*)(lds + MOE_LDS_OFF) + 32,
                  (size_t)1024 * DM * 2, (size_t)256 * DM * 2, 0, G, bid};
    EpiMoe1 E{(bf16_t*)(ws + WS_HM)};
    g8::gemm_phase<EpiMoe1, MoeSched<2>, true>(lds, DM, DM, DM, S, E);
}
DI void phase_moe2(const Params& p, LAS unsigned char* lds, int bid, int G, int l) {
    unsigned char* ws = ows(p);
    moe_tables(p, lds, l);
    MoeSched<3> S{(const char*)(ws + WS_HM), (const char*)(ws + WS_WD) + (size_t)l * NEXP * DM * DEXP * 2, nullptr, (LAS const int*)(lds + MOE_LDS_OFF), (LAS const int*)(lds + MOE_LDS_OFF) + 32,
                  (size_t)DM * DEXP * 2, (size_t)256 * DEXP * 2, (size_t)256 * DEXP * 2, G, bid};
    EpiMoe2 E{(bf16_t*)(ws + WS_YB)};
    g8::gemm_phase<EpiMoe2, MoeSched<3>, false>(lds, DEXP, DEXP, DEXP, S, E);
}

DI void phase_ln2(const Params& p, LAS unsigned char* lds, int bid, int G, int l) {
    unsigned char* ws = ows(p);
    moe_tables(p, lds, l);
    LAS const int* mp = (LAS const int*)(lds + MOE_LDS_OFF) + 32;
    const int tid = otid(), lane = tid & 63, wave = tid >> 6;
    const float* X1 = (const float*)(ws + WS_Y); const bf16_t* YB = (const bf16_t*)(ws + WS_YB); const int* ROUTE = (const int*)(ws + WS_ROUTE);
    const float* g = p.in[I_LN2G] + l * DM; const float* bt = p.in[I_LN2B] + l * DM;
    float* out = p.out; bf16_t* XB = (bf16_t*)(ws + WS_XB);
    for (int row = bid * 8 + wave; row < NT; row += G * 8) {
        const int* rp = ROUTE + (size_t)row * 8;
        const int e0 = rp[0], pos0 = rp[1], e1 = rp[2], pos1 = rp[3]; const float g0 = __int_as_float(rp[4]), g1 = __int_as_float(rp[5]);
        const size_t s0 = (size_t)(256 * mp[e0] + pos0), s1 = (size_t)(256 * mp[e1] + pos1);
        f32x4 v[8]; float sm = 0.f;
#pragma unroll
        for (int j = 0; j < 8; ++j) {
            const int col = 4 * lane + 256 * j;
            const f32x4 x = *(const f32x4*)(X1 + (size_t)row * DM + col);
            const u32x2 a = *(const u32x2*)(YB + s0 * DM + col), b = *(const u32x2*)(YB + s1 * DM + col);
            const f32x4 ya = {bflo(a.x), bfhi(a.x), bflo(a.y), bfhi(a.y)}, yb = {bflo(b.x), bfhi(b.x), bflo(b.y), bfhi(b.y)};
            v[j] = x * ALPHA + (ya * g0 + yb * g1);
            sm += (v[j].x + v[j].y) + (v[j].z + v[j].w);
        }
        const float mean = wave_sum(sm) * (1.0f / DM); float sq = 0.f;
#pragma unroll
        for (int j = 0; j < 8; ++j) { v[j] = v[j] - mean; sq += (v[j].x * v[j].x + v[j].y * v[j].y) + (v[j].z * v[j].z + v[j].w * v[j].w); }
        const float rstd = rsq_(wave_sum(sq) * (1.0f / DM) + EPS);
#pragma unroll
        for (int j = 0; j < 8; ++j) {
            const int col = 4 * lane + 256 * j;
            const f32x4 y = v[j] * rstd * *(const f32x4*)(g + col) + *(const f32x4*)(bt + col);
            *(f32x4*)(out + (size_t)row * DM + col) = y;
            *(u32x2*)(XB + (size_t)row * DM + col) = (u32x2){pk2(y.x, y.y), pk2(y.z, y.w)};
        }
    }
}


#define GAS __attribute__((address_space(1)))
typedef GAS unsigned gu32;
#define XB_TMO      128
#define XB_XCNT(j)  (256  + 64 * (j))
#define XB_XSUB(j)  (1280 + 64 * (j))
#define XB_XGEN(j)  (2304 + 64 * (j))
#define XB_TOP      3328
#define XB_TOPGEN   3392
#define XCD_BAR_WORDS 3456
#define XB_SPIN_CAP (1u << 18)

__device__ __forceinline__ unsigned xb_ld(unsigned* p)              { return __hip_atomic_load(p, __ATOMIC_RELAXED, __HIP_MEMORY_SCOPE_AGENT); }
__device__ __forceinline__ unsigned xb_add(unsigned* p, unsigned v) { return __hip_atomic_fetch_add(p, v, __ATOMIC_RELAXED, __HIP_MEMORY_SCOPE_AGENT); }
__device__ __forceinline__ unsigned xb_xcc_id() { return (unsigned)__builtin_amdgcn_s_getreg((3 << 11) | 20) & 0xFu; }
#define XB_SPIN(cond, bar) do { unsigned _sp = 0; while (cond) { __builtin_amdgcn_s_sleep(1); \
    if ((++_sp & 255u) == 0u) { if (xb_ld(&(bar)[XB_TMO])) break; if (_sp > XB_SPIN_CAP) { atomicAdd(&(bar)[XB_TMO], 1u); break; } } } } while (0)

struct XcdBarrier {
    unsigned* bar; unsigned x;
    volatile LAS unsigned* st;
};

__device__ __forceinline__ XcdBarrier xcd_barrier_post(unsigned* bar, volatile LAS unsigned* st) {
    XcdBarrier b; b.bar = bar; b.x = xb_xcc_id(); b.st = st;
    if (threadIdx.x == 0) (void)xb_add(&bar[XB_XCNT(b.x)], 1u);
    return b;
}
__device__ __forceinline__ void xcd_barrier_complete(unsigned* bar, unsigned x, unsigned& nloc, unsigned& nx) {
    const unsigned G = gridDim.x * gridDim.y * gridDim.z;
    unsigned sum, cnt, mine, sp = 0u;
    for (;;) {
        sum = 0u; cnt = 0u; mine = 0u;
#pragma unroll
        for (unsigned j = 0; j < 16; ++j) { const unsigned c = xb_ld(&bar[XB_XCNT(j)]); sum += c; cnt += (c > 0u) ? 1u : 0u; mine = (j == x) ? c : mine; }
        if (sum == G) break;
        __builtin_amdgcn_s_sleep(1);
        if ((++sp & 255u) == 0u) { if (xb_ld(&bar[XB_TMO])) break; if (sp > XB_SPIN_CAP) { atomicAdd(&bar[XB_TMO], 1u); break; } }
    }
    nloc = mine > 0u ? mine : 1u; nx = cnt > 0u ? cnt : 1u;
}

__device__ __forceinline__ void xcd_barrier(const XcdBarrier& b) {
    asm volatile("s_waitcnt vmcnt(0)" ::: "memory");
    __syncthreads();
    if (threadIdx.x == 0) {
        unsigned* bar = b.bar;
        __builtin_amdgcn_s_waitcnt(0);
        unsigned nloc = b.st[0], nx = b.st[1];
        if (nloc == 0u) { xcd_barrier_complete(bar, xb_xcc_id(), nloc, nx); b.st[0] = nloc; b.st[1] = nx; }
        const unsigned bx = xb_xcc_id();
        const unsigned old = xb_add(&bar[XB_XSUB(bx)], 1u);
        const unsigned gen = old / nloc;
        if (old + 1u == (gen + 1u) * nloc) {
            __builtin_amdgcn_fence(__ATOMIC_RELEASE, "agent");
            asm volatile("s_waitcnt vmcnt(0)" ::: "memory");
            const unsigned og = xb_add(&bar[XB_TOP], 1u);
            const unsigned tg = og / nx;
            if (og + 1u == (tg + 1u) * nx) xb_add(&bar[XB_TOPGEN], 1u);
            else XB_SPIN(xb_ld(&bar[XB_TOPGEN]) == tg, bar);
            __builtin_amdgcn_fence(__ATOMIC_ACQUIRE, "agent");
            xb_add(&bar[XB_XGEN(bx)], 1u);
            asm volatile("s_waitcnt vmcnt(0)" ::: "memory");
        } else {
            XB_SPIN(xb_ld(&bar[XB_XGEN(bx)]) == gen, bar);
            __builtin_amdgcn_fence(__ATOMIC_ACQUIRE, "agent");
            asm volatile("s_waitcnt vmcnt(0)" ::: "memory");
        }
    }
    __syncthreads();
}


constexpr int BARST_OFF = MOE_LDS_OFF + 1024;
#ifndef REP_KS
#define REP_KS 1
#endif
#ifndef REP_LN2
#define REP_LN2 1
#endif
#ifndef REP_INP
#define REP_INP 1
#endif
#ifndef REP_MOE1
#define REP_MOE1 1
#endif
__global__ void __launch_bounds__(NTHR, 2) mega_fwd(Params p) {
    extern __shared__ __attribute__((aligned(16))) unsigned char lds_[];
    LAS unsigned char* lds = (LAS unsigned char*)lds_;
    const int bid0 = blockIdx.x, G0 = gridDim.x;
    if (threadIdx.x == 0) *(LAS u32x4*)(lds + BARST_OFF) = (u32x4){0u, 0u, 0u, 0u};
    __syncthreads();
    XcdBarrier bar = xcd_barrier_post((unsigned*)(p.ws + WS_CTL) + CW_BAR, (volatile LAS unsigned*)(lds + BARST_OFF));
#define OPQ() do { bid = bid0; G = G0; asm volatile("" : "+s"(bid), "+s"(G)); } while (0)
    int bid, G; OPQ();
    phase_prologue(p, lds, bid, G);
    xcd_barrier(bar);
    for (int l = 0; l < DEPTH; ++l) {
        for (int r_ = 0; r_ < REP_INP; ++r_) { OPQ(); phase_inproj(p, lds, bid, G, l); }
        xcd_barrier(bar);
        for (int r_ = 0; r_ < REP_KS; ++r_) { OPQ(); phase_krope(p, bid, G, l);
        OPQ(); phase_sgu(p, lds, bid, G, l); }
        __syncthreads();
        OPQ(); phase_mla_proj(p, lds, bid, G, l);
        xcd_barrier(bar);
        OPQ(); phase_attn_hgrn(p, lds, l);
        xcd_barrier(bar);
        OPQ(); phase_outproj(p, lds, bid, G, l);
        xcd_barrier(bar);
        OPQ(); phase_ln1_router(p, lds, bid, G, l);
        xcd_barrier(bar);
        for (int r_ = 0; r_ < REP_MOE1; ++r_) { OPQ(); phase_moe1(p, lds, bid, G, l); }
        xcd_barrier(bar);
        OPQ(); phase_moe2(p, lds, bid, G, l);
        xcd_barrier(bar);
        for (int r_ = 0; r_ < REP_LN2; ++r_) { OPQ(); phase_ln2(p, lds, bid, G, l); }
        xcd_barrier(bar);
    }
#undef OPQ
}

extern "C" void kernel_launch(void* const* d_in, const int* in_sizes, int n_in, void* d_out, int out_size, void* d_ws, size_t ws_size, hipStream_t stream) {
    static int grid = 0;
    if (grid == 0) {
        if (n_in != 25 || out_size != NT * DM || ws_size < WS_END) { fprintf(stderr, "kernel_launch: unexpected sizes n_in %d out %d ws %zu (need %zu)\n", n_in, out_size, ws_size, (size_t)WS_END); grid = -1; return; }
        int dev = 0, cus = 0, per_cu = 0;
        if (hipGetDevice(&dev) != hipSuccess || hipDeviceGetAttribute(&cus, hipDeviceAttributeMultiprocessorCount, dev) != hipSuccess) { grid = -1; return; }
        if (hipFuncSetAttribute((const void*)mega_fwd, hipFuncAttributeMaxDynamicSharedMemorySize, LDS_BYTES) != hipSuccess) { fprintf(stderr, "kernel_launch: hipFuncSetAttribute failed\n"); grid = -1; return; }
        if (hipOccupancyMaxActiveBlocksPerMultiprocessor(&per_cu, (const void*)mega_fwd, NTHR, LDS_BYTES) != hipSuccess || per_cu < 1) { fprintf(stderr, "kernel_launch: occupancy query says %d blocks per CU\n", per_cu); (void)hipGetLastError(); grid = -1; return; }
        grid = cus;
    }
    if (grid < 0) return;
    (void)hipMemsetAsync((char*)d_ws + WS_CTL, 0, CTL_BYTES, stream);
    Params p{};
    for (int i = 0; i < 25; ++i) p.in[i] = (const float*)d_in[i];
    p.out = (float*)d_out; p.ws = (unsigned char*)d_ws; p.layer = 0; p.pad = 0;
    hipLaunchKernelGGL(mega_fwd, dim3(grid), dim3(NTHR), LDS_BYTES, stream, p);
}
```

Before: 6.627 ms.

## Overlap weight conversion, split krope across waves, add local HGRN phase, bf16 residuals

```diff
diff --git a/kernel.hip b/kernel.hip
--- a/kernel.hip
+++ b/kernel.hip
@@ -53,7 +53,10 @@
 constexpr size_t WS_TOK = WS_ROUTE + al((size_t)NT * 8 * 4);
 constexpr size_t WS_HM = WS_TOK + al((size_t)NEXP * NT * 4);
 constexpr size_t WS_YB = WS_HM + al((size_t)MAXSLOT * DEXP * 2);
-constexpr size_t WS_END = WS_YB + al((size_t)MAXSLOT * DM * 2);
+constexpr size_t WS_HU = WS_YB + al((size_t)MAXSLOT * DM * 2);
+constexpr size_t WS_HQG = WS_HU + al((size_t)1024 * 65536);
+constexpr size_t WS_HDL = WS_HQG + al((size_t)1024 * 16384);
+constexpr size_t WS_END = WS_HDL + al((size_t)1024 * 512);
 
 constexpr int CW_TMO = 0;
 constexpr int CW_CNT = 1024;
@@ -87,6 +90,11 @@
     int layer;
     int pad;
 };
+constexpr size_t PTR_TAB_BYTES = 65536;
+template <bool DIRECT> DI const float* pinT(const Params& p, unsigned char* ws, int i) {
+    if constexpr (DIRECT) return p.in[i];
+    else return (const float*)(const __attribute__((address_space(1))) float*)(((const unsigned long long*)(ws + WS_CTL + PTR_TAB_BYTES))[i]);
+}
 DI unsigned char* ows(const Params& p) { __attribute__((address_space(1))) unsigned char* w = (__attribute__((address_space(1))) unsigned char*)p.ws; asm volatile("" : "+s"(w)); return (unsigned char*)w; }
 
 namespace g8 {
@@ -230,47 +238,82 @@
        I_RGW, I_RGB, I_REW, I_REB, I_EWG, I_EWU, I_EWD, I_LN2G, I_LN2B };
 
 enum { TK_WIN = 0, TK_WUQ, TK_WUKV, TK_WOUT, TK_GATE, TK_UP, TK_DOWN };
-DI void transpose_item(const float* W, int K, int N, int kind, bf16_t* dst0, bf16_t* dst1, const float* sc, LAS float* scr, int item, int lane) {
-    const int nblk = N / 32, kb = item / nblk, nb = item % nblk, k0 = 64 * kb, n0 = 32 * nb;
-#pragma unroll 8
-    for (int i = 0; i < 32; ++i) { const int kk = 2 * i + (lane >> 5); scr[kk * 33 + (lane & 31)] = W[(size_t)(k0 + kk) * N + n0 + (lane & 31)]; }
+struct ConvItem { const float* src; bf16_t* dst0; bf16_t* dst1; const float* sc; int K, N, kind, k0, n0; };
+DI void conv_load(const ConvItem& c, f32x4 (&v)[16], int lane) {
+    const int c16 = lane & 15, r4 = lane >> 4;
+#pragma unroll
+    for (int i = 0; i < 16; ++i) v[i] = __builtin_nontemporal_load((const f32x4*)(c.src + (size_t)(c.k0 + 4 * i + r4) * c.N + c.n0 + 4 * c16));
+}
+DI void conv_store(const ConvItem& ci, const f32x4 (&v)[16], LAS float* scr, int lane) {
+    const int c16 = lane & 15, r4 = lane >> 4, K = ci.K, kind = ci.kind;
+#pragma unroll
+    for (int i = 0; i < 16; ++i) { LAS float* d = scr + (4 * i + r4) * 65 + 4 * c16; d[0] = v[i].x; d[1] = v[i].y; d[2] = v[i].z; d[3] = v[i].w; }
     asm volatile("s_waitcnt lgkmcnt(0)" ::: "memory");
     const int c = lane & 7;
     float s8[8];
 #pragma unroll
-    for (int i = 0; i < 8; ++i) s8[i] = sc ? sc[k0 + 8 * c + i] : 1.0f;
-#pragma unroll
-    for (int j = 0; j < 4; ++j) {
-        const int nl = (lane >> 3) + 8 * j, n = n0 + nl; const LAS float* s = scr + (8 * c) * 33 + nl;
-        u32x4 o; o.x = pk2(s[0 * 33] * s8[0], s[1 * 33] * s8[1]); o.y = pk2(s[2 * 33] * s8[2], s[3 * 33] * s8[3]); o.z = pk2(s[4 * 33] * s8[4], s[5 * 33] * s8[5]); o.w = pk2(s[6 * 33] * s8[6], s[7 * 33] * s8[7]);
-        bf16_t* d = dst0; int row = n;
+    for (int i = 0; i < 8; ++i) s8[i] = ci.sc ? ci.sc[ci.k0 + 8 * c + i] : 1.0f;
+#pragma unroll
+    for (int j = 0; j < 8; ++j) {
+        const int nl = (lane >> 3) + 8 * j, n = ci.n0 + nl; const LAS float* s = scr + (8 * c) * 65 + nl;
+        u32x4 o; o.x = pk2(s[0 * 65] * s8[0], s[1 * 65] * s8[1]); o.y = pk2(s[2 * 65] * s8[2], s[3 * 65] * s8[3]); o.z = pk2(s[4 * 65] * s8[4], s[5 * 65] * s8[5]); o.w = pk2(s[6 * 65] * s8[6], s[7 * 65] * s8[7]);
+        bf16_t* d = ci.dst0; int row = n;
         if (kind == TK_WIN) { if (n >= 4096) { const int jj = n - 4096; row = 4096 + 2 * (jj & 31) + (jj >> 5); } }
         else if (kind == TK_WUQ) { const int h = n / 192, cc = n % 192; if (cc >= 128) { const int jj = cc - 128; row = h * 192 + 128 + 2 * (jj & 31) + (jj >> 5); } }
-        else if (kind == TK_WUKV) { const int h = n >> 8, cc = n & 255; if (cc < 128) row = h * 128 + cc; else { d = dst1; row = h * 128 + cc - 128; } }
+        else if (kind == TK_WUKV) { const int h = n >> 8, cc = n & 255; if (cc < 128) row = h * 128 + cc; else { d = ci.dst1; row = h * 128 + cc - 128; } }
         else if (kind == TK_GATE) row = (n >> 7) * 256 + (n & 127);
         else if (kind == TK_UP) row = (n >> 7) * 256 + 128 + (n & 127);
-        *(u32x4*)(d + (size_t)row * K + k0 + 8 * c) = o;
+        *(u32x4*)(d + (size_t)row * K + ci.k0 + 8 * c) = o;
     }
     asm volatile("s_waitcnt lgkmcnt(0)" ::: "memory");
 }
 
+constexpr int IT_WIN = 32 * 65, IT_WUQ = 8 * 24, IT_WUKV = 8 * 32, IT_WOUT = 32 * 32, IT_E = 256, IT_LAYER = IT_WIN + IT_WUQ + IT_WUKV + IT_WOUT + NEXP * 3 * IT_E;
+template <bool DIRECT> DI ConvItem conv_desc(const Params& p, unsigned char* ws, int l, int r) {
+    ConvItem c; c.dst1 = nullptr; c.sc = nullptr; int item;
+    if (r < IT_WIN) { c.src = pinT<DIRECT>(p, ws, I_WIN) + (size_t)l * DM * DIN; c.K = DM; c.N = DIN; c.kind = TK_WIN; c.dst0 = (bf16_t*)(ws + WS_WIN) + (size_t)l * DIN * DM; item = r; }
+    else if ((r -= IT_WIN) < IT_WUQ) { c.src = pinT<DIRECT>(p, ws, I_WUQ) + (size_t)l * 512 * 1536; c.K = 512; c.N = 1536; c.kind = TK_WUQ; c.dst0 = (bf16_t*)(ws + WS_WUQ) + (size_t)l * 1536 * 512; c.sc = pinT<DIRECT>(p, ws, I_QNG) + l * 512; item = r; }
+    else if ((r -= IT_WUQ) < IT_WUKV) { c.src = pinT<DIRECT>(p, ws, I_WUKV) + (size_t)l * 512 * 2048; c.K = 512; c.N = 2048; c.kind = TK_WUKV; c.dst0 = (bf16_t*)(ws + WS_WUK) + (size_t)l * 1024 * 512; c.dst1 = (bf16_t*)(ws + WS_WUV) + (size_t)l * 1024 * 512; c.sc = pinT<DIRECT>(p, ws, I_KVNG) + l * 512; item = r; }
+    else if ((r -= IT_WUKV) < IT_WOUT) { c.src = pinT<DIRECT>(p, ws, I_WOUT) + (size_t)l * DM * DM; c.K = DM; c.N = DM; c.kind = TK_WOUT; c.dst0 = (bf16_t*)(ws + WS_WOUT) + (size_t)l * DM * DM; item = r; }
+    else { r -= IT_WOUT; const int e = r / (3 * IT_E), r2 = r % (3 * IT_E), ty = r2 / IT_E; item = r2 % IT_E; const size_t le = (size_t)l * NEXP + e;
+        if (ty == 0) { c.src = pinT<DIRECT>(p, ws, I_EWG) + le * DM * DEXP; c.K = DM; c.N = DEXP; c.kind = TK_GATE; c.dst0 = (bf16_t*)(ws + WS_WGU) + le * 1024 * DM; }
+        else if (ty == 1) { c.src = pinT<DIRECT>(p, ws, I_EWU) + le * DM * DEXP; c.K = DM; c.N = DEXP; c.kind = TK_UP; c.dst0 = (bf16_t*)(ws + WS_WGU) + le * 1024 * DM; }
+        else { c.src = pinT<DIRECT>(p, ws, I_EWD) + le * DEXP * DM; c.K = DEXP; c.N = DM; c.kind = TK_DOWN; c.dst0 = (bf16_t*)(ws + WS_WD) + le * DM * DEXP; } }
+    const int nblk = c.N / 64; c.k0 = 64 * (item / nblk); c.n0 = 64 * (item % nblk);
+    return c;
+}
+template <bool DIRECT> DI void conv_range(const Params& p, unsigned char* ws, int l, int first, int step, int end, LAS float* scr, int lane) {
+    if (first >= end) return;
+    f32x4 va[16], vb[16];
+    ConvItem ca = conv_desc<DIRECT>(p, ws, l, first), cb = ca;
+    conv_load(ca, va, lane);
+    for (int it = first; it < end; it += 2 * step) {
+        const bool hb = it + step < end;
+        if (hb) { cb = conv_desc<DIRECT>(p, ws, l, it + step); conv_load(cb, vb, lane); }
+        conv_store(ca, va, scr, lane);
+        if (!hb) break;
+        const bool ha = it + 2 * step < end;
+        if (ha) { ca = conv_desc<DIRECT>(p, ws, l, it + 2 * step); conv_load(ca, va, lane); }
+        conv_store(cb, vb, scr, lane);
+        if (!ha) break;
+    }
+}
+constexpr int CONV_UNIT = 64, N_CONV_UNITS = (IT_LAYER + CONV_UNIT - 1) / CONV_UNIT;
+DI void conv_unit(const Params& p, LAS unsigned char* lds, int l, int u) {
+    unsigned char* ws = ows(p);
+    const int tid = otid(), lane = tid & 63, wave = __builtin_amdgcn_readfirstlane(tid >> 6);
+    LAS float* scr = (LAS float*)(lds + wave * 16640);
+    const int hi = (u + 1) * CONV_UNIT < IT_LAYER ? (u + 1) * CONV_UNIT : IT_LAYER;
+    conv_range<false>(p, ws, l, u * CONV_UNIT + wave, 8, hi, scr, lane);
+}
+
 DI void phase_prologue(const Params& p, LAS unsigned char* lds, int bid, int G) {
-    const int tid = otid(), lane = tid & 63, wave = tid >> 6;
+    const int tid = otid(), lane = tid & 63, wave = __builtin_amdgcn_readfirstlane(tid >> 6);
     unsigned char* ws = ows(p);
-    LAS float* scr = (LAS float*)(lds + wave * 16384);
+    LAS float* scr = (LAS float*)(lds + wave * 16640);
     const int gw = bid * 8 + wave, NGW = G * 8;
-    constexpr int IT_WIN = 32 * 130, IT_WUQ = 8 * 48, IT_WUKV = 8 * 64, IT_WOUT = 32 * 64, IT_E = 512, IT_LAYER = IT_WIN + IT_WUQ + IT_WUKV + IT_WOUT + NEXP * 3 * IT_E;
-    for (int it = gw; it < DEPTH * IT_LAYER; it += NGW) {
-        const int l = it / IT_LAYER; int r = it % IT_LAYER;
-        if (r < IT_WIN) { transpose_item(p.in[I_WIN] + (size_t)l * DM * DIN, DM, DIN, TK_WIN, (bf16_t*)(ws + WS_WIN) + (size_t)l * DIN * DM, nullptr, nullptr, scr, r, lane); continue; } r -= IT_WIN;
-        if (r < IT_WUQ) { transpose_item(p.in[I_WUQ] + (size_t)l * 512 * 1536, 512, 1536, TK_WUQ, (bf16_t*)(ws + WS_WUQ) + (size_t)l * 1536 * 512, nullptr, p.in[I_QNG] + l * 512, scr, r, lane); continue; } r -= IT_WUQ;
-        if (r < IT_WUKV) { transpose_item(p.in[I_WUKV] + (size_t)l * 512 * 2048, 512, 2048, TK_WUKV, (bf16_t*)(ws + WS_WUK) + (size_t)l * 1024 * 512, (bf16_t*)(ws + WS_WUV) + (size_t)l * 1024 * 512, p.in[I_KVNG] + l * 512, scr, r, lane); continue; } r -= IT_WUKV;
-        if (r < IT_WOUT) { transpose_item(p.in[I_WOUT] + (size_t)l * DM * DM, DM, DM, TK_WOUT, (bf16_t*)(ws + WS_WOUT) + (size_t)l * DM * DM, nullptr, nullptr, scr, r, lane); continue; } r -= IT_WOUT;
-        const int e = r / (3 * IT_E), r2 = r % (3 * IT_E), ty = r2 / IT_E, r3 = r2 % IT_E; const size_t le = (size_t)l * NEXP + e;
-        if (ty == 0) transpose_item(p.in[I_EWG] + le * DM * DEXP, DM, DEXP, TK_GATE, (bf16_t*)(ws + WS_WGU) + le * 1024 * DM, nullptr, nullptr, scr, r3, lane);
-        else if (ty == 1) transpose_item(p.in[I_EWU] + le * DM * DEXP, DM, DEXP, TK_UP, (bf16_t*)(ws + WS_WGU) + le * 1024 * DM, nullptr, nullptr, scr, r3, lane);
-        else transpose_item(p.in[I_EWD] + le * DEXP * DM, DEXP, DM, TK_DOWN, (bf16_t*)(ws + WS_WD) + le * DM * DEXP, nullptr, nullptr, scr, r3, lane);
-    }
+    if (bid == 0 && tid < 25) ((unsigned long long*)(ws + WS_CTL + PTR_TAB_BYTES))[tid] = (unsigned long long)p.in[tid];
+    conv_range<true>(p, ws, 0, gw, NGW, IT_LAYER, scr, lane);
     const int gt = bid * NTHR + tid, NG = G * NTHR;
     {
         const f32x4* x4 = (const f32x4*)p.in[I_X]; u32x2* xb = (u32x2*)(ws + WS_XB);
@@ -302,21 +345,22 @@
         for (int i = gt; i < DEPTH * 4 * 128 * 128; i += NG) { const int s = i & 127, t = (i >> 7) & 127; o[i] = f2bf(s <= t ? w[i] : 0.f); }
     }
     {
+        const float* rgw = p.in[I_RGW]; const float* rew = p.in[I_REW]; const float* l1g = p.in[I_LN1G]; const float* l1b = p.in[I_LN1B]; const float* rgb = p.in[I_RGB]; const float* reb = p.in[I_REB];
         float* rw = (float*)(ws + WS_ROUTW);
         for (int i = gt; i < DEPTH * 48 * DM; i += NG) {
             const int k = i % DM, n = (i / DM) % 48, l = i / (DM * 48);
             float w = 0.f;
-            if (n < 4) w = p.in[I_RGW][((size_t)l * DM + k) * 4 + n]; else if (n < 36) w = p.in[I_REW][((size_t)l * DM + k) * 32 + (n - 4)];
-            rw[i] = w * p.in[I_LN1G][l * DM + k];
+            if (n < 4) w = rgw[((size_t)l * DM + k) * 4 + n]; else if (n < 36) w = rew[((size_t)l * DM + k) * 32 + (n - 4)];
+            rw[i] = w * l1g[l * DM + k];
         }
         float* rc = (float*)(ws + WS_ROUTC);
         for (int it = gw; it < DEPTH * 48; it += NGW) {
             const int l = it / 48, n = it % 48; float s1 = 0.f, s0 = 0.f;
             if (n < 36) for (int k = lane; k < DM; k += 64) {
-                const float w = (n < 4) ? p.in[I_RGW][((size_t)l * DM + k) * 4 + n] : p.in[I_REW][((size_t)l * DM + k) * 32 + (n - 4)];
-                s1 += w * p.in[I_LN1G][l * DM + k]; s0 += w * p.in[I_LN1B][l * DM + k]; }
+                const float w = (n < 4) ? rgw[((size_t)l * DM + k) * 4 + n] : rew[((size_t)l * DM + k) * 32 + (n - 4)];
+                s1 += w * l1g[l * DM + k]; s0 += w * l1b[l * DM + k]; }
             s1 = wave_sum(s1); s0 = wave_sum(s0);
-            if (lane == 0) { const float bias = (n < 4) ? p.in[I_RGB][l * 4 + n] : (n < 36 ? p.in[I_REB][l * 32 + n - 4] : 0.f); rc[(l * 2 + 0) * 48 + n] = s0 + bias; rc[(l * 2 + 1) * 48 + n] = s1; }
+            if (lane == 0) { const float bias = (n < 4) ? rgb[l * 4 + n] : (n < 36 ? reb[l * 32 + n - 4] : 0.f); rc[(l * 2 + 0) * 48 + n] = s0 + bias; rc[(l * 2 + 1) * 48 + n] = s1; }
         }
     }
 }
@@ -388,34 +432,39 @@
     g8::gemm_phase<EpiInProj, g8::StaticSched, false>(lds, DM, DM, DM, S, E);
 }
 
-DI void phase_krope(const Params& p, int bid, int G, int l) {
+DI void phase_krope(const Params& p, LAS unsigned char* lds, int bid, int G, int l) {
     unsigned char* ws = ows(p);
-    const int tid = otid(), lane = tid & 63, wave = tid >> 6, fr = lane & 15, fq = lane >> 4;
+    const int tid = otid(), lane = tid & 63, wave = __builtin_amdgcn_readfirstlane(tid >> 6), fr = lane & 15, fq = lane >> 4;
     const bf16_t* X = (const bf16_t*)(ws + WS_XB); const bf16_t* W = (const bf16_t*)(ws + WS_WIN) + ((size_t)l * DIN + 4096) * DM;
     const float* cs = (const float*)(ws + WS_COS); bf16_t* KR = (bf16_t*)(ws + WS_KR);
-    for (int task = bid * 8 + wave; task < NT / 16; task += G * 8) {
+    LAS float* PART = (LAS float*)lds;
+    for (int task = bid; task < NT / 16; task += G) {
         const int r0 = task * 16;
         f32x4 acc[4];
 #pragma unroll
         for (int n = 0; n < 4; ++n) acc[n] = (f32x4){0.f, 0.f, 0.f, 0.f};
-        const bf16_t* ap = X + (size_t)(r0 + fr) * DM + 8 * fq;
-        const bf16_t* bp = W + (size_t)fr * DM + 8 * fq;
-#pragma unroll 4
-        for (int s = 0; s < DM / 32; ++s) {
-            const bf16x8 a = *(const bf16x8*)(ap + 32 * s);
-#pragma unroll
-            for (int n = 0; n < 4; ++n) { const bf16x8 b = *(const bf16x8*)(bp + (size_t)(16 * n) * DM + 32 * s); acc[n] = __builtin_amdgcn_mfma_f32_16x16x32_bf16(a, b, acc[n], 0, 0, 0); }
-        }
+        const bf16_t* ap = X + (size_t)(r0 + fr) * DM + 256 * wave + 8 * fq;
+        const bf16_t* bp = W + (size_t)fr * DM + 256 * wave + 8 * fq;
+#pragma unroll
+        for (int s2 = 0; s2 < 8; ++s2) {
+            const bf16x8 a = *(const bf16x8*)(ap + 32 * s2);
+#pragma unroll
+            for (int n = 0; n < 4; ++n) { const bf16x8 b = *(const bf16x8*)(bp + (size_t)(16 * n) * DM + 32 * s2); acc[n] = __builtin_amdgcn_mfma_f32_16x16x32_bf16(a, b, acc[n], 0, 0, 0); }
+        }
+        __syncthreads();
 #pragma unroll
         for (int n = 0; n < 4; ++n)
 #pragma unroll
-            for (int i = 0; i < 4; ++i) {
-                const int row = r0 + 4 * fq + i, col = 16 * n + fr, j = col >> 1;
-                const float v = acc[n][i], o = __shfl_xor(v, 1);
-                const float c = cs[(size_t)row * 32 + j], s = cs[(size_t)NT * 32 + (size_t)row * 32 + j];
-                const float y = (col & 1) ? (v * c + o * s) : (v * c - o * s);
-                KR[(size_t)row * 64 + col] = f2bf(y);
-            }
+            for (int i = 0; i < 4; ++i) PART[(wave * 16 + 4 * fq + i) * 64 + 16 * n + fr] = acc[n][i];
+        __syncthreads();
+        {
+            const int row = tid >> 5, j = tid & 31; float x1 = 0.f, x2 = 0.f;
+#pragma unroll
+            for (int w = 0; w < 8; ++w) { const f32x2 v = *(const LAS f32x2*)(PART + (w * 16 + row) * 64 + 2 * j); x1 += v.x; x2 += v.y; }
+            const size_t grow = (size_t)(r0 + row);
+            const float c = cs[grow * 32 + j], sn = cs[(size_t)NT * 32 + grow * 32 + j];
+            *(unsigned*)(KR + grow * 64 + 2 * j) = pk2(x1 * c - x2 * sn, x2 * c + x1 * sn);
+        }
     }
 }
 
@@ -424,27 +473,32 @@
     const int tid = otid(), lane = tid & 63, wave = tid >> 6, fr = lane & 15, fq = lane >> 4;
     const bf16_t* HB = (const bf16_t*)(ws + WS_HB); bf16_t* CAT = (bf16_t*)(ws + WS_CAT);
     const bf16_t* SW = (const bf16_t*)(ws + WS_SGUW) + (size_t)l * 4 * 128 * 128;
-    const float* lng = p.in[I_SGU_LNG] + l * 512; const float* lnb = p.in[I_SGU_LNB] + l * 512; const float* sb = p.in[I_SGU_B] + l * 512;
+    const float* lng = pinT<false>(p, ws, I_SGU_LNG) + l * 512; const float* lnb = pinT<false>(p, ws, I_SGU_LNB) + l * 512; const float* sb = pinT<false>(p, ws, I_SGU_B) + l * 512;
     constexpr int TS = 272;
     LAS unsigned char* T = lds;
     for (int unit = bid; unit < 128 * 4; unit += G) {
         const int ci = unit >> 2, g = unit & 3, rbase = ci * 128;
         __syncthreads();
-        for (int rr = 0; rr < 16; ++rr) {
-            const int s = wave * 16 + rr, row = rbase + s;
-            const u32x4 raw = *(const u32x4*)(HB + (size_t)row * 4096 + 512 + 8 * lane);
-            float v[8] = {bflo(raw.x), bfhi(raw.x), bflo(raw.y), bfhi(raw.y), bflo(raw.z), bfhi(raw.z), bflo(raw.w), bfhi(raw.w)};
-            float sm = 0.f;
-#pragma unroll
-            for (int i = 0; i < 8; ++i) sm += v[i];
-            const float mean = wave_sum(sm) * (1.0f / 512.0f);
-            float sq = 0.f;
-#pragma unroll
-            for (int i = 0; i < 8; ++i) { v[i] -= mean; sq += v[i] * v[i]; }
-            const float rstd = rsq_(wave_sum(sq) * (1.0f / 512.0f) + EPS);
-            if ((lane >> 4) == g) {
-#pragma unroll
-                for (int i = 0; i < 8; ++i) { const int c = 8 * lane + i, d = c & 127; const float y = v[i] * rstd * lng[c] + lnb[c];
+        for (int rr = 0; rr < 4; ++rr) {
+            const int s = wave * 16 + rr * 4 + fq, row = rbase + s;
+            float v[4][8]; float sm = 0.f;
+#pragma unroll
+            for (int j = 0; j < 4; ++j) { const u32x4 raw = *(const u32x4*)(HB + (size_t)row * 4096 + 512 + 128 * j + 8 * fr);
+                v[j][0] = bflo(raw.x); v[j][1] = bfhi(raw.x); v[j][2] = bflo(raw.y); v[j][3] = bfhi(raw.y); v[j][4] = bflo(raw.z); v[j][5] = bfhi(raw.z); v[j][6] = bflo(raw.w); v[j][7] = bfhi(raw.w);
+#pragma unroll
+                for (int i = 0; i < 8; ++i) sm += v[j][i]; }
+            sm += __shfl_xor(sm, 1); sm += __shfl_xor(sm, 2); sm += __shfl_xor(sm, 4); sm += __shfl_xor(sm, 8);
+            const float mean = sm * (1.0f / 512.0f); float sq = 0.f;
+#pragma unroll
+            for (int j = 0; j < 4; ++j)
+#pragma unroll
+                for (int i = 0; i < 8; ++i) { v[j][i] -= mean; sq += v[j][i] * v[j][i]; }
+            sq += __shfl_xor(sq, 1); sq += __shfl_xor(sq, 2); sq += __shfl_xor(sq, 4); sq += __shfl_xor(sq, 8);
+            const float rstd = rsq_(sq * (1.0f / 512.0f) + EPS);
+#pragma unroll
+            for (int j = 0; j < 4; ++j) if (j == g) {
+#pragma unroll
+                for (int i = 0; i < 8; ++i) { const int c = 128 * j + 8 * fr + i, d = 8 * fr + i; const float y = v[j][i] * rstd * lng[c] + lnb[c];
                     *(LAS bf16_t*)(T + d * TS + s * 2) = f2bf(y); }
             }
         }
@@ -469,124 +523,163 @@
     }
 }
 
-constexpr int HQ_OFF = 0, HK_OFF = 17408, HG_OFF = 34816, HKD_OFF = 52224, HV_OFF = 70656, HP_OFF = 89088, HSEG_OFF = 98304, HDL_OFF = 102400, HSS_OFF = 102912;
+constexpr int HQ_OFF = 0, HK_OFF = 17408, HG_OFF = 34816, HKD_OFF = 52224, HV_OFF = 70656, HP_OFF = 89088, HSEG_OFF = 98304;
 constexpr int HS_T = 272, HS_S = 144;
-DI void hgrn_stream_unit(const bf16_t* HB, const float* LOGF, const float* ng, bf16_t* CAT, LAS unsigned char* lds, int b, int h, int cfull, int cend) {
+#define HG_BAR() do { asm volatile("s_waitcnt lgkmcnt(0)" ::: "memory"); __builtin_amdgcn_s_barrier(); asm volatile("" ::: "memory"); } while (0)
+DI void hgrn_local_unit(const bf16_t* HB, const float* LOGF, float* OI, float* UU, bf16_t* QGg, float* DLg, LAS unsigned char* lds, int b, int h, int c) {
     const int tid = otid(), lane = tid & 63, wave = __builtin_amdgcn_readfirstlane(tid >> 6), fr = lane & 15, fq = lane >> 4;
     const int kp = lane, seg = wave;
-    f32x4 S[8];
-#pragma unroll
-    for (int a = 0; a < 8; ++a) S[a] = (f32x4){0.f, 0.f, 0.f, 0.f};
+    const size_t unit = (size_t)((b * 4 + h) * 64 + c), rowb = (size_t)b * SEQ;
+    f32x2 lf[8]; unsigned qr[8], kr[8], vr[8];
+#pragma unroll
+    for (int i = 0; i < 8; ++i) { const size_t row = rowb + c * 64 + 8 * seg + i;
+        lf[i] = *(const f32x2*)(LOGF + row * 512 + h * 128 + 2 * kp); const bf16_t* hp = HB + row * 4096 + h * 128 + 2 * kp;
+        qr[i] = *(const unsigned*)(hp + 1024); kr[i] = *(const unsigned*)(hp + 1536); vr[i] = *(const unsigned*)(hp + 2048); }
     __syncthreads();
     if (tid < 128) { const int t = (tid < 64) ? (tid >> 2) : 32 + ((tid - 64) >> 2), s0 = ((tid < 64) ? 16 : 48) + 4 * (tid & 3);
-        *(LAS u32x2*)(lds + HP_OFF + t * HS_S + s0 * 2) = (u32x2){0u, 0u}; }
-#define HG_BAR() do { asm volatile("s_waitcnt lgkmcnt(0)" ::: "memory"); __builtin_amdgcn_s_barrier(); asm volatile("" ::: "memory"); } while (0)
-    f32x2 lf[8]; unsigned qr[8], kr[8], vr[8];
-    const size_t rowb = (size_t)b * SEQ;
-#define HG_LOAD(c) do { _Pragma("unroll") for (int i = 0; i < 8; ++i) { const size_t row = rowb + (c) * 64 + 8 * seg + i; \
-        lf[i] = *(const f32x2*)(LOGF + row * 512 + h * 128 + 2 * kp); const bf16_t* hp = HB + row * 4096 + h * 128 + 2 * kp; \
-        qr[i] = *(const unsigned*)(hp + 1024); kr[i] = *(const unsigned*)(hp + 1536); vr[i] = *(const unsigned*)(hp + 2048); } } while (0)
-    HG_LOAD(0);
-    for (int c = 0; c < cend; ++c) {
-        const bool full = c >= cfull;
-        { float c0 = 0.f, c1 = 0.f;
-#pragma unroll
-          for (int i = 0; i < 8; ++i) { c0 += lf[i].x; c1 += lf[i].y; lf[i].x = c0; lf[i].y = c1; }
-          *(LAS f32x2*)(lds + HSEG_OFF + (seg * 128 + 2 * kp) * 4) = (f32x2){c0, c1}; }
-        HG_BAR();
-        { f32x2 off = {0.f, 0.f}, R = {0.f, 0.f}, GL = {0.f, 0.f};
-#pragma unroll
-          for (int j = 0; j < 8; ++j) { const f32x2 tj = *(const LAS f32x2*)(lds + HSEG_OFF + (j * 128 + 2 * kp) * 4); if (j < seg) off += tj; if (j < 4) R += tj; GL += tj; }
-          const f32x2 eR = {__expf(R.x), __expf(R.y)}, eGR = {__expf(GL.x - R.x), __expf(GL.y - R.y)};
-          float kd0[8], kd1[8];
-#pragma unroll
-          for (int i = 0; i < 8; ++i) {
-              const int t = 8 * seg + i; const float g0 = off.x + lf[i].x, g1 = off.y + lf[i].y;
-              const float e10 = __expf(g0 - R.x), e11 = __expf(g1 - R.y), e20 = __expf(R.x - g0), e21 = __expf(R.y - g1), e30 = e10 * eR.x, e31 = e11 * eR.y, e40 = e20 * eGR.x, e41 = e21 * eGR.y;
-              const float q0 = bflo(qr[i]), q1 = bfhi(qr[i]), k0 = bflo(kr[i]), k1 = bfhi(kr[i]);
-              if (full) {
-              *(LAS unsigned*)(lds + HQ_OFF + t * HS_T + kp * 4) = pk2(q0 * e10, q1 * e11);
-              *(LAS unsigned*)(lds + HK_OFF + t * HS_T + kp * 4) = pk2(k0 * e20, k1 * e21);
-              *(LAS unsigned*)(lds + HG_OFF + t * HS_T + kp * 4) = pk2(q0 * e30, q1 * e31); }
-              kd0[i] = k0 * e40; kd1[i] = k1 * e41;
-          }
-          *(LAS u32x4*)(lds + HKD_OFF + (2 * kp) * HS_S + 16 * seg) = (u32x4){pk2(kd0[0], kd0[1]), pk2(kd0[2], kd0[3]), pk2(kd0[4], kd0[5]), pk2(kd0[6], kd0[7])};
-          *(LAS u32x4*)(lds + HKD_OFF + (2 * kp + 1) * HS_S + 16 * seg) = (u32x4){pk2(kd1[0], kd1[1]), pk2(kd1[2], kd1[3]), pk2(kd1[4], kd1[5]), pk2(kd1[6], kd1[7])};
-          u32x4 v0, v1;
-          v0.x = (vr[0] & 0xffffu) | (vr[1] << 16); v0.y = (vr[2] & 0xffffu) | (vr[3] << 16); v0.z = (vr[4] & 0xffffu) | (vr[5] << 16); v0.w = (vr[6] & 0xffffu) | (vr[7] << 16);
-          v1.x = (vr[0] >> 16) | (vr[1] & 0xffff0000u); v1.y = (vr[2] >> 16) | (vr[3] & 0xffff0000u); v1.z = (vr[4] >> 16) | (vr[5] & 0xffff0000u); v1.w = (vr[6] >> 16) | (vr[7] & 0xffff0000u);
-          *(LAS u32x4*)(lds + HV_OFF + (2 * kp) * HS_S + 16 * seg) = v0;
-          *(LAS u32x4*)(lds + HV_OFF + (2 * kp + 1) * HS_S + 16 * seg) = v1;
-          if (seg == 0) *(LAS f32x2*)(lds + HDL_OFF + 2 * kp * 4) = (f32x2){__expf(GL.x), __expf(GL.y)};
-        }
-        if (c + 1 < cend) HG_LOAD(c + 1);
-        u32x4 gsr[2] = {(u32x4){0u, 0u, 0u, 0u}, (u32x4){0u, 0u, 0u, 0u}};
-        if (full) {
-#pragma unroll
-        for (int jj = 0; jj < 2; ++jj) gsr[jj] = *(const u32x4*)(HB + (rowb + c * 64 + (lane >> 1) + 32 * jj) * 4096 + 2560 + h * 128 + 16 * wave + 8 * (lane & 1));
-        }
-        HG_BAR();
-        if (full) {
-        for (int rep = 0; rep < 2; ++rep) {
-            const int idx = wave + 8 * rep; if (idx >= 10) break;
-            const int a = (int)((0x3221110000ULL >> (4 * idx)) & 0xf), bt = (int)((0x3323213210ULL >> (4 * idx)) & 0xf);
-            f32x4 pacc = {0.f, 0.f, 0.f, 0.f};
-#pragma unroll
-            for (int ks = 0; ks < 4; ++ks) {
-                const bf16x8 af = *(const LAS bf16x8*)(lds + HK_OFF + (16 * a + fr) * HS_T + (32 * ks + 8 * fq) * 2);
-                const bf16x8 bf = *(const LAS bf16x8*)(lds + HQ_OFF + (16 * bt + fr) * HS_T + (32 * ks + 8 * fq) * 2);
-                pacc = __builtin_amdgcn_mfma_f32_16x16x32_bf16(af, bf, pacc, 0, 0, 0);
-            }
-            const int t = 16 * bt + fr, s0 = 16 * a + 4 * fq;
-#pragma unroll
-            for (int i = 0; i < 4; ++i) if (s0 + i > t) pacc[i] = 0.f;
-            *(LAS u32x2*)(lds + HP_OFF + t * HS_S + s0 * 2) = (u32x2){pk2(pacc[0], pacc[1]), pk2(pacc[2], pacc[3])};
-        }
-        HG_BAR();
-        }
+        unsigned z = 0u; asm volatile("" : "+v"(z));
+        *(LAS u32x2*)(lds + HP_OFF + t * HS_S + s0 * 2) = (u32x2){z, z}; }
+    { float c0 = 0.f, c1 = 0.f;
+#pragma unroll
+      for (int i = 0; i < 8; ++i) { c0 += lf[i].x; c1 += lf[i].y; lf[i].x = c0; lf[i].y = c1; }
+      *(LAS f32x2*)(lds + HSEG_OFF + (seg * 128 + 2 * kp) * 4) = (f32x2){c0, c1}; }
+    HG_BAR();
+    { f32x2 off = {0.f, 0.f}, R = {0.f, 0.f}, GL = {0.f, 0.f};
+#pragma unroll
+      for (int j = 0; j < 8; ++j) { const f32x2 tj = *(const LAS f32x2*)(lds + HSEG_OFF + (j * 128 + 2 * kp) * 4); if (j < seg) off += tj; if (j < 4) R += tj; GL += tj; }
+      const f32x2 eR = {__expf(R.x), __expf(R.y)}, eGR = {__expf(GL.x - R.x), __expf(GL.y - R.y)};
+      float kd0[8], kd1[8];
+#pragma unroll
+      for (int i = 0; i < 8; ++i) {
+          const int t = 8 * seg + i; const float g0 = off.x + lf[i].x, g1 = off.y + lf[i].y;
+          const float e10 = __expf(g0 - R.x), e11 = __expf(g1 - R.y), e20 = __expf(R.x - g0), e21 = __expf(R.y - g1), e30 = e10 * eR.x, e31 = e11 * eR.y, e40 = e20 * eGR.x, e41 = e21 * eGR.y;
+          const float q0 = bflo(qr[i]), q1 = bfhi(qr[i]), k0 = bflo(kr[i]), k1 = bfhi(kr[i]);
+          *(LAS unsigned*)(lds + HQ_OFF + t * HS_T + kp * 4) = pk2(q0 * e10, q1 * e11);
+          *(LAS unsigned*)(lds + HK_OFF + t * HS_T + kp * 4) = pk2(k0 * e20, k1 * e21);
+          *(LAS unsigned*)(lds + HG_OFF + t * HS_T + kp * 4) = pk2(q0 * e30, q1 * e31);
+          kd0[i] = k0 * e40; kd1[i] = k1 * e41;
+      }
+      *(LAS u32x4*)(lds + HKD_OFF + (2 * kp) * HS_S + 16 * seg) = (u32x4){pk2(kd0[0], kd0[1]), pk2(kd0[2], kd0[3]), pk2(kd0[4], kd0[5]), pk2(kd0[6], kd0[7])};
+      *(LAS u32x4*)(lds + HKD_OFF + (2 * kp + 1) * HS_S + 16 * seg) = (u32x4){pk2(kd1[0], kd1[1]), pk2(kd1[2], kd1[3]), pk2(kd1[4], kd1[5]), pk2(kd1[6], kd1[7])};
+      u32x4 v0, v1;
+      v0.x = (vr[0] & 0xffffu) | (vr[1] << 16); v0.y = (vr[2] & 0xffffu) | (vr[3] << 16); v0.z = (vr[4] & 0xffffu) | (vr[5] << 16); v0.w = (vr[6] & 0xffffu) | (vr[7] << 16);
+      v1.x = (vr[0] >> 16) | (vr[1] & 0xffff0000u); v1.y = (vr[2] >> 16) | (vr[3] & 0xffff0000u); v1.z = (vr[4] >> 16) | (vr[5] & 0xffff0000u); v1.w = (vr[6] >> 16) | (vr[7] & 0xffff0000u);
+      *(LAS u32x4*)(lds + HV_OFF + (2 * kp) * HS_S + 16 * seg) = v0;
+      *(LAS u32x4*)(lds + HV_OFF + (2 * kp + 1) * HS_S + 16 * seg) = v1;
+      if (seg == 0) *(f32x2*)(DLg + unit * 128 + 2 * kp) = (f32x2){__expf(GL.x), __expf(GL.y)};
+    }
+    HG_BAR();
+    for (int rep = 0; rep < 2; ++rep) {
+        const int idx = wave + 8 * rep; if (idx >= 10) break;
+        const int a = (int)((0x3221110000ULL >> (4 * idx)) & 0xf), bt = (int)((0x3323213210ULL >> (4 * idx)) & 0xf);
+        f32x4 pacc = {0.f, 0.f, 0.f, 0.f};
+#pragma unroll
+        for (int ks = 0; ks < 4; ++ks) {
+            const bf16x8 af = *(const LAS bf16x8*)(lds + HK_OFF + (16 * a + fr) * HS_T + (32 * ks + 8 * fq) * 2);
+            const bf16x8 bf = *(const LAS bf16x8*)(lds + HQ_OFF + (16 * bt + fr) * HS_T + (32 * ks + 8 * fq) * 2);
+            pacc = __builtin_amdgcn_mfma_f32_16x16x32_bf16(af, bf, pacc, 0, 0, 0);
+        }
+        const int t = 16 * bt + fr, s0 = 16 * a + 4 * fq;
+#pragma unroll
+        for (int i = 0; i < 4; ++i) if (s0 + i > t) pacc[i] = 0.f;
+        *(LAS u32x2*)(lds + HP_OFF + t * HS_S + s0 * 2) = (u32x2){pk2(pacc[0], pacc[1]), pk2(pacc[2], pacc[3])};
+    }
+#pragma unroll
+    for (int jj = 0; jj < 2; ++jj) { const int pp = tid + 512 * jj, t = pp >> 4, c16 = pp & 15;
+        *(u32x4*)(QGg + unit * 8192 + t * 128 + c16 * 8) = *(const LAS u32x4*)(lds + HG_OFF + t * HS_T + c16 * 16); }
+    HG_BAR();
+    {
+        bf16x8 vf[2];
+#pragma unroll
+        for (int ss = 0; ss < 2; ++ss) vf[ss] = *(const LAS bf16x8*)(lds + HV_OFF + (16 * wave + fr) * HS_S + (32 * ss + 8 * fq) * 2);
+        u32x4* oi = (u32x4*)OI + (unit * 8 + wave) * 2 * 64 + lane;
+        f32x4 oacc[4];
+#pragma unroll
+        for (int bt = 0; bt < 4; ++bt) {
+            f32x4 acc = {0.f, 0.f, 0.f, 0.f};
+#pragma unroll
+            for (int ss = 0; ss < 2; ++ss) if (32 * ss <= 16 * bt + 15) {
+                const bf16x8 pf = *(const LAS bf16x8*)(lds + HP_OFF + (16 * bt + fr) * HS_S + (32 * ss + 8 * fq) * 2);
+                acc = __builtin_amdgcn_mfma_f32_16x16x32_bf16(pf, vf[ss], acc, 0, 0, 0);
+            }
+            oacc[bt] = acc;
+        }
+#pragma unroll
+        for (int pr = 0; pr < 2; ++pr) oi[pr * 64] = (u32x4){pk2(oacc[2 * pr][0], oacc[2 * pr][1]), pk2(oacc[2 * pr][2], oacc[2 * pr][3]), pk2(oacc[2 * pr + 1][0], oacc[2 * pr + 1][1]), pk2(oacc[2 * pr + 1][2], oacc[2 * pr + 1][3])};
+        u32x4* uu = (u32x4*)UU + (unit * 8 + wave) * 4 * 64 + lane;
+        f32x4 uacc[8];
+#pragma unroll
+        for (int a = 0; a < 8; ++a) {
+            f32x4 acc = {0.f, 0.f, 0.f, 0.f};
+#pragma unroll
+            for (int ss = 0; ss < 2; ++ss) {
+                const bf16x8 kf = *(const LAS bf16x8*)(lds + HKD_OFF + (16 * a + fr) * HS_S + (32 * ss + 8 * fq) * 2);
+                acc = __builtin_amdgcn_mfma_f32_16x16x32_bf16(kf, vf[ss], acc, 0, 0, 0);
+            }
+            uacc[a] = acc;
+        }
+#pragma unroll
+        for (int a2 = 0; a2 < 4; ++a2) uu[a2 * 64] = (u32x4){pk2(uacc[2 * a2][0], uacc[2 * a2][1]), pk2(uacc[2 * a2][2], uacc[2 * a2][3]), pk2(uacc[2 * a2 + 1][0], uacc[2 * a2 + 1][1]), pk2(uacc[2 * a2 + 1][2], uacc[2 * a2 + 1][3])};
+    }
+}
+DI void phase_hgrn_local(const Params& p, LAS unsigned char* lds, int bid, int G, int l) {
+    unsigned char* ws = ows(p);
+    for (int u = bid; u < 1024; u += G) { const int bh = u >> 6, c = u & 63;
+        hgrn_local_unit((const bf16_t*)(ws + WS_HB), (const float*)(ws + WS_LOGF), (float*)(ws + WS_OH), (float*)(ws + WS_HU), (bf16_t*)(ws + WS_HQG), (float*)(ws + WS_HDL), lds, bh >> 2, bh & 3, c); }
+}
+constexpr int SQ_OFF = 0, SOT_OFF = 34816, SSS_OFF = 67584, SDL_OFF = 71680;
+struct HsW { u32x4 oi[2], u[4]; };
+struct HsQ { u32x4 q[2]; f32x4 d; };
+DI void hgrn_seq_unit(const bf16_t* HB, const float* OI, const float* UU, const bf16_t* QGg, const float* DLg, const float* ng, bf16_t* CAT, LAS unsigned char* lds, int b, int h) {
+    const int tid = otid(), lane = tid & 63, wave = __builtin_amdgcn_readfirstlane(tid >> 6), fr = lane & 15, fq = lane >> 4;
+    const size_t unit0 = (size_t)((b * 4 + h) * 64), rowb = (size_t)b * SEQ;
+    f32x4 S[8];
+#pragma unroll
+    for (int a = 0; a < 8; ++a) S[a] = (f32x4){0.f, 0.f, 0.f, 0.f};
+    HsW w0, w1, w2; HsQ q1, q2; u32x4 g0[2], g1[2];
+    w2 = HsW{}; q2 = HsQ{};
+#define HS_LOADW(W, c) do { const size_t un = unit0 + (c); const u32x4* oi_ = (const u32x4*)OI + (un * 8 + wave) * 2 * 64 + lane; const u32x4* uu_ = (const u32x4*)UU + (un * 8 + wave) * 4 * 64 + lane; \
+        asm volatile("" : "+v"(oi_), "+v"(uu_)); W.oi[0] = oi_[0]; W.oi[1] = oi_[64]; W.u[0] = uu_[0]; W.u[1] = uu_[64]; W.u[2] = uu_[128]; W.u[3] = uu_[192]; } while (0)
+#define HS_LOADQ(Qs, c) do { _Pragma("unroll") for (int jj = 0; jj < 2; ++jj) { const int pp = tid + 512 * jj; Qs.q[jj] = *(const u32x4*)(QGg + (unit0 + (c)) * 8192 + (pp >> 4) * 128 + (pp & 15) * 8); } \
+        Qs.d = (tid < 32) ? *(const f32x4*)(DLg + (unit0 + (c)) * 128 + 4 * (tid & 31)) : (f32x4){0.f, 0.f, 0.f, 0.f}; } while (0)
+#define HS_STOREQ(Qs, buf) do { _Pragma("unroll") for (int jj = 0; jj < 2; ++jj) { const int pp = tid + 512 * jj; *(LAS u32x4*)(lds + SQ_OFF + (buf) * 17408 + (pp >> 4) * HS_T + (pp & 15) * 16) = Qs.q[jj]; } \
+        if (tid < 32) *(LAS f32x4*)(lds + SDL_OFF + (buf) * 512 + tid * 16) = Qs.d; } while (0)
+#define HS_LOADG(Gs, c) do { _Pragma("unroll") for (int jj = 0; jj < 2; ++jj) Gs[jj] = *(const u32x4*)(HB + (rowb + (c) * 64 + (lane >> 1) + 32 * jj) * 4096 + 2560 + h * 128 + 16 * wave + 8 * (lane & 1)); } while (0)
+    const int v0 = h * 128 + 16 * wave + 8 * (lane & 1);
+    const f32x4 gn0 = *(const f32x4*)(ng + v0), gn1 = *(const f32x4*)(ng + v0 + 4);
+    __syncthreads();
+    HS_LOADQ(q1, 0); HS_LOADW(w0, 0); HS_LOADG(g0, 0);
+    HS_STOREQ(q1, 0);
+    HS_LOADQ(q1, 1); HS_LOADW(w1, 1);
+    HG_BAR();
+    for (int c = 0; c < SEQ / 64; ++c) {
+        const int buf = c & 1;
+        if (c + 2 < SEQ / 64) { HS_LOADQ(q2, c + 2); HS_LOADW(w2, c + 2); }
+        if (c + 1 < SEQ / 64) HS_LOADG(g1, c + 1);
         f32x4 o[4];
-#pragma unroll
-        for (int bt = 0; bt < 4; ++bt) o[bt] = (f32x4){0.f, 0.f, 0.f, 0.f};
         {
             bf16x8 sf[4];
 #pragma unroll
             for (int a2 = 0; a2 < 4; ++a2) { const u32x4 w = {pk2(S[2 * a2][0], S[2 * a2][1]), pk2(S[2 * a2][2], S[2 * a2][3]), pk2(S[2 * a2 + 1][0], S[2 * a2 + 1][1]), pk2(S[2 * a2 + 1][2], S[2 * a2 + 1][3])}; sf[a2] = __builtin_bit_cast(bf16x8, w); }
-            bf16x8 vf[2];
-#pragma unroll
-            for (int ss = 0; ss < 2; ++ss) vf[ss] = *(const LAS bf16x8*)(lds + HV_OFF + (16 * wave + fr) * HS_S + (32 * ss + 8 * fq) * 2);
-            if (full) {
 #pragma unroll
             for (int bt = 0; bt < 4; ++bt) {
-                f32x4 acc = {0.f, 0.f, 0.f, 0.f};
-#pragma unroll
-                for (int ss = 0; ss < 2; ++ss) if (32 * ss <= 16 * bt + 15) {
-                    const bf16x8 pf = *(const LAS bf16x8*)(lds + HP_OFF + (16 * bt + fr) * HS_S + (32 * ss + 8 * fq) * 2);
-                    acc = __builtin_amdgcn_mfma_f32_16x16x32_bf16(pf, vf[ss], acc, 0, 0, 0);
-                }
+                const u32x4 ow = w0.oi[bt >> 1];
+                f32x4 acc = (bt & 1) ? (f32x4){bflo(ow.z), bfhi(ow.z), bflo(ow.w), bfhi(ow.w)} : (f32x4){bflo(ow.x), bfhi(ow.x), bflo(ow.y), bfhi(ow.y)};
 #pragma unroll
                 for (int a2 = 0; a2 < 4; ++a2) {
-                    const LAS unsigned char* gp = lds + HG_OFF + (16 * bt + fr) * HS_T + (32 * a2 + 4 * fq) * 2;
+                    const LAS unsigned char* gp = lds + SQ_OFF + buf * 17408 + (16 * bt + fr) * HS_T + (32 * a2 + 4 * fq) * 2;
                     const u32x2 lo = *(const LAS u32x2*)gp, hi = *(const LAS u32x2*)(gp + 32);
                     const u32x4 w = {lo.x, lo.y, hi.x, hi.y};
                     acc = __builtin_amdgcn_mfma_f32_16x16x32_bf16(__builtin_bit_cast(bf16x8, w), sf[a2], acc, 0, 0, 0);
                 }
                 o[bt] = acc;
             }
-            }
-#pragma unroll
-            for (int a = 0; a < 8; ++a) {
-                const f32x4 dl = *(const LAS f32x4*)(lds + HDL_OFF + (16 * a + 4 * fq) * 4);
-                f32x4 acc = S[a] * dl;
-#pragma unroll
-                for (int ss = 0; ss < 2; ++ss) {
-                    const bf16x8 kf = *(const LAS bf16x8*)(lds + HKD_OFF + (16 * a + fr) * HS_S + (32 * ss + 8 * fq) * 2);
-                    acc = __builtin_amdgcn_mfma_f32_16x16x32_bf16(kf, vf[ss], acc, 0, 0, 0);
-                }
-                S[a] = acc;
-            }
-        }
-        if (!full) continue;
-        LAS unsigned char* ot = lds + HQ_OFF + wave * 4096;
+#pragma unroll
+            for (int a = 0; a < 8; ++a) { const u32x4 uw = w0.u[a >> 1];
+                const f32x4 uv = (a & 1) ? (f32x4){bflo(uw.z), bfhi(uw.z), bflo(uw.w), bfhi(uw.w)} : (f32x4){bflo(uw.x), bfhi(uw.x), bflo(uw.y), bfhi(uw.y)};
+                S[a] = S[a] * *(const LAS f32x4*)(lds + SDL_OFF + buf * 512 + (16 * a + 4 * fq) * 4) + uv; }
+        }
+        LAS unsigned char* ot = lds + SOT_OFF + wave * 4096;
 #pragma unroll
         for (int bt = 0; bt < 4; ++bt)
 #pragma unroll
@@ -598,30 +691,32 @@
             const LAS unsigned char* rp = ot + ((lane >> 1) + 32 * jj) * 64 + (lane & 1) * 32;
             orow[jj][0] = *(const LAS f32x4*)rp; orow[jj][1] = *(const LAS f32x4*)(rp + 16);
             const f32x4 a = orow[jj][0], bb = orow[jj][1];
-            float q2 = (a.x * a.x + a.y * a.y) + (a.z * a.z + a.w * a.w) + (bb.x * bb.x + bb.y * bb.y) + (bb.z * bb.z + bb.w * bb.w);
-            q2 += __shfl_xor(q2, 1);
-            if ((lane & 1) == 0) *(LAS float*)(lds + HSS_OFF + (((lane >> 1) + 32 * jj) * 8 + wave) * 4) = q2;
-        }
+            float q2s = (a.x * a.x + a.y * a.y) + (a.z * a.z + a.w * a.w) + (bb.x * bb.x + bb.y * bb.y) + (bb.z * bb.z + bb.w * bb.w);
+            q2s += __shfl_xor(q2s, 1);
+            if ((lane & 1) == 0) *(LAS float*)(lds + SSS_OFF + buf * 2048 + (((lane >> 1) + 32 * jj) * 8 + wave) * 4) = q2s;
+        }
+        if (c + 1 < SEQ / 64) HS_STOREQ(q1, buf ^ 1);
         HG_BAR();
-        {
-            const int v0 = h * 128 + 16 * wave + 8 * (lane & 1);
-            const f32x4 gn0 = *(const f32x4*)(ng + v0), gn1 = *(const f32x4*)(ng + v0 + 4);
-#pragma unroll
-            for (int jj = 0; jj < 2; ++jj) {
-                const int t = (lane >> 1) + 32 * jj;
-                const LAS float* sp = (const LAS float*)(lds + HSS_OFF + t * 32);
-                const f32x4 s0 = *(const LAS f32x4*)sp, s1 = *(const LAS f32x4*)(sp + 4);
-                const float ssum = (s0.x + s0.y) + (s0.z + s0.w) + (s1.x + s1.y) + (s1.z + s1.w);
-                const float rstd = rsq_(ssum * (1.0f / 128.0f) + EPS);
-                const u32x4 g = gsr[jj];
-                const f32x4 y0 = orow[jj][0] * rstd * gn0 * (f32x4){bflo(g.x), bfhi(g.x), bflo(g.y), bfhi(g.y)};
-                const f32x4 y1 = orow[jj][1] * rstd * gn1 * (f32x4){bflo(g.z), bfhi(g.z), bflo(g.w), bfhi(g.w)};
-                *(u32x4*)(CAT + (rowb + c * 64 + t) * DM + 512 + v0) = (u32x4){pk2(y0.x, y0.y), pk2(y0.z, y0.w), pk2(y1.x, y1.y), pk2(y1.z, y1.w)};
-            }
-        }
-    }
-#undef HG_LOAD
-}
+#pragma unroll
+        for (int jj = 0; jj < 2; ++jj) {
+            const int t = (lane >> 1) + 32 * jj;
+            const LAS float* sp = (const LAS float*)(lds + SSS_OFF + buf * 2048 + t * 32);
+            const f32x4 s0 = *(const LAS f32x4*)sp, s1 = *(const LAS f32x4*)(sp + 4);
+            const float ssum = (s0.x + s0.y) + (s0.z + s0.w) + (s1.x + s1.y) + (s1.z + s1.w);
+            const float rstd = rsq_(ssum * (1.0f / 128.0f) + EPS);
+            const u32x4 g = g0[jj];
+            const f32x4 y0 = orow[jj][0] * rstd * gn0 * (f32x4){bflo(g.x), bfhi(g.x), bflo(g.y), bfhi(g.y)};
+            const f32x4 y1 = orow[jj][1] * rstd * gn1 * (f32x4){bflo(g.z), bfhi(g.z), bflo(g.w), bfhi(g.w)};
+            *(u32x4*)(CAT + (rowb + c * 64 + t) * DM + 512 + v0) = (u32x4){pk2(y0.x, y0.y), pk2(y0.z, y0.w), pk2(y1.x, y1.y), pk2(y1.z, y1.w)};
+        }
+        w0 = w1; w1 = w2; q1 = q2; g0[0] = g1[0]; g0[1] = g1[1];
+    }
+#undef HS_LOADQ
+#undef HS_STOREQ
+#undef HS_LOADW
+#undef HS_LOADG
+}
+#undef HG_BAR
 
 DI float rstd_from_ssq(const float* SSQ, int row, int which) {
     const f32x4 a = *(const f32x4*)(SSQ + (size_t)row * 16 + which * 8), b = *(const f32x4*)(SSQ + (size_t)row * 16 + which * 8 + 4);
@@ -743,13 +838,13 @@
         ksrc_off[i] = kfromR[i] ? (key * 64 + 8 * (cc - 16)) : (key * 1024 + h * 128 + 8 * cc); }
     int vsrc_off[2], vdst[2];
 #pragma unroll
-    for (int i = 0; i < 2; ++i) { const int id = tid + 512 * i, d = id >> 3, cc = id & 7; vdst[i] = d * AT_VS + cc * 16; vsrc_off[i] = d * SEQ + 8 * cc; }
+    for (int i = 0; i < 2; ++i) { const int id = tid + 512 * i, d = id >> 3, cc = id & 7; vdst[i] = d * AT_VS + (cc >> 1) * 32 + (cc & 1) * 8; vsrc_off[i] = d * SEQ + 8 * cc; }
     const bf16_t* KNb = KNg + (size_t)b * SEQ * 1024; const bf16_t* KRb = KRg + (size_t)b * SEQ * 64; const bf16_t* VTb = VTg + (size_t)(b * 8 + h) * 128 * SEQ;
     u32x4 kreg[3], vreg[2];
 #define AT_LOAD(j) do { _Pragma("unroll") for (int i = 0; i < 3; ++i) kreg[i] = kfromR[i] ? *(const u32x4*)(KRb + (size_t)(j) * 64 * 64 + ksrc_off[i]) : *(const u32x4*)(KNb + (size_t)(j) * 64 * 1024 + ksrc_off[i]); \
                         _Pragma("unroll") for (int i = 0; i < 2; ++i) vreg[i] = *(const u32x4*)(VTb + (size_t)(j) * 64 + vsrc_off[i]); } while (0)
 #define AT_STORE(buf) do { _Pragma("unroll") for (int i = 0; i < 3; ++i) *(LAS u32x4*)(Kb + (buf) * AT_KBUF + kdst[i]) = kreg[i]; \
-                           _Pragma("unroll") for (int i = 0; i < 2; ++i) *(LAS u32x4*)(Vb + (buf) * AT_VBUF + vdst[i]) = vreg[i]; } while (0)
+                           _Pragma("unroll") for (int i = 0; i < 2; ++i) { *(LAS u32x2*)(Vb + (buf) * AT_VBUF + vdst[i]) = (u32x2){vreg[i].x, vreg[i].y}; *(LAS u32x2*)(Vb + (buf) * AT_VBUF + vdst[i] + 16) = (u32x2){vreg[i].z, vreg[i].w}; } } while (0)
     __syncthreads();
     AT_LOAD(0); AT_STORE(0);
     __syncthreads();
@@ -779,17 +874,19 @@
             for (int r = 1; r < 16; ++r) mx = fmaxf(mx, s0[r]);
 #pragma unroll
             for (int r = 0; r < 16; ++r) mx = fmaxf(mx, s1[r]);
-            mx = fmaxf(mx, __shfl_xor(mx, 32));
-            const float m_new = fmaxf(m_run, mx), alpha = __builtin_amdgcn_exp2f(m_run - m_new);
-            m_run = m_new;
+            { auto rr = __builtin_amdgcn_permlane32_swap(__float_as_uint(mx), __float_as_uint(mx), false, false); mx = fmaxf(__uint_as_float(rr[0]), __uint_as_float(rr[1])); }
+            if (!__all(mx - m_run <= 8.0f)) {
+                const float m_new = fmaxf(m_run, mx), alpha = __builtin_amdgcn_exp2f(m_run - m_new);
+                m_run = m_new; l_run *= alpha;
+#pragma unroll
+                for (int d = 0; d < 4; ++d)
+#pragma unroll
+                    for (int r = 0; r < 16; ++r) o[d][r] *= alpha;
+            }
             float ps = 0.f;
 #pragma unroll
-            for (int r = 0; r < 16; ++r) { s0[r] = __builtin_amdgcn_exp2f(s0[r] - m_new); s1[r] = __builtin_amdgcn_exp2f(s1[r] - m_new); ps += s0[r] + s1[r]; }
-            l_run = l_run * alpha + ps;
-#pragma unroll
-            for (int d = 0; d < 4; ++d)
-#pragma unroll
-                for (int r = 0; r < 16; ++r) o[d][r] *= alpha;
+            for (int r = 0; r < 16; ++r) { s0[r] = __builtin_amdgcn_exp2f(s0[r] - m_run); s1[r] = __builtin_amdgcn_exp2f(s1[r] - m_run); ps += s0[r] + s1[r]; }
+            l_run += ps;
             bf16x8 pb[4];
 #pragma unroll
             for (int s2 = 0; s2 < 2; ++s2) {
@@ -798,15 +895,13 @@
                 w1.x = pk2(s1[8 * s2 + 0], s1[8 * s2 + 1]); w1.y = pk2(s1[8 * s2 + 2], s1[8 * s2 + 3]); w1.z = pk2(s1[8 * s2 + 4], s1[8 * s2 + 5]); w1.w = pk2(s1[8 * s2 + 6], s1[8 * s2 + 7]);
                 pb[s2] = __builtin_bit_cast(bf16x8, w0); pb[2 + s2] = __builtin_bit_cast(bf16x8, w1);
             }
-            const LAS unsigned char* vb_ = Vb + buf * AT_VBUF + c * AT_VS + 8 * hi;
+            const LAS unsigned char* vb_ = Vb + buf * AT_VBUF + c * AT_VS + 16 * hi;
 #pragma unroll
             for (int d = 0; d < 4; ++d)
 #pragma unroll
                 for (int kk = 0; kk < 4; ++kk) {
-                    const LAS unsigned char* vp = vb_ + d * 32 * AT_VS + kk * 32;
-                    const u32x2 lo = *(const LAS u32x2*)vp, hi2 = *(const LAS u32x2*)(vp + 16);
-                    const u32x4 av = {lo.x, lo.y, hi2.x, hi2.y};
-                    o[d] = __builtin_amdgcn_mfma_f32_32x32x16_bf16(__builtin_bit_cast(bf16x8, av), pb[kk], o[d], 0, 0, 0);
+                    const bf16x8 av = *(const LAS bf16x8*)(vb_ + d * 32 * AT_VS + kk * 32);
+                    o[d] = __builtin_amdgcn_mfma_f32_32x32x16_bf16(av, pb[kk], o[d], 0, 0, 0);
                 }
         }
         if (j + 1 < ntile) AT_STORE(buf ^ 1);
@@ -814,7 +909,8 @@
     }
 #undef AT_LOAD
 #undef AT_STORE
-    const float l_tot = l_run + __shfl_xor(l_run, 32), inv = 1.0f / l_tot;
+    float l_tot; { auto rr = __builtin_amdgcn_permlane32_swap(__float_as_uint(l_run), __float_as_uint(l_run), false, false); l_tot = __uint_as_float(rr[0]) + __uint_as_float(rr[1]); }
+    const float inv = rcp_(l_tot);
     bf16_t* op = CAT + (size_t)(b * SEQ + qrow) * DM + 1024 + h * 128 + 4 * hi;
 #pragma unroll
     for (int d = 0; d < 4; ++d)
@@ -826,31 +922,46 @@
 }
 constexpr int CW_QUEUE = 4096;
 constexpr int QWORD_OFF = MOE_LDS_OFF + 2048;
+constexpr int KCONV = 10;
+DI int q_pop(unsigned* head, LAS unsigned char* lds) {
+    __syncthreads();
+    if (threadIdx.x == 0) *(LAS unsigned*)(lds + QWORD_OFF) = atomicAdd(head, 1u);
+    __syncthreads();
+    return __builtin_amdgcn_readfirstlane((int)*(LAS unsigned*)(lds + QWORD_OFF));
+}
 DI void phase_attn_hgrn(const Params& p, LAS unsigned char* lds, int l) {
     unsigned char* ws = ows(p);
     const bf16_t* Q = (const bf16_t*)(ws + WS_Q); const bf16_t* KN = (const bf16_t*)(ws + WS_KN); const bf16_t* KR = (const bf16_t*)(ws + WS_KR); const bf16_t* VT = (const bf16_t*)(ws + WS_VT);
-    const bf16_t* HB = (const bf16_t*)(ws + WS_HB); const float* LOGF = (const float*)(ws + WS_LOGF);
+    const bf16_t* HB = (const bf16_t*)(ws + WS_HB);
     bf16_t* CAT = (bf16_t*)(ws + WS_CAT);
-    unsigned* qh = (unsigned*)(ws + WS_CTL) + CW_QUEUE + l * 8 * 16;
+    unsigned* qa = (unsigned*)(ws + WS_CTL) + CW_QUEUE + (l * 3 + 0) * 8 * 16; unsigned* qc = qa + 8 * 16; unsigned* qr = qc + 8 * 16;
+    const float* hng = pinT<false>(p, ws, I_HNORM) + l * 512;
     const int x0 = (int)(__builtin_amdgcn_s_getreg((3 << 11) | 20) & 7u);
-    for (int dx = 0; dx < 8; ++dx) {
-        const int x = (x0 + dx) & 7;
-        for (;;) {
-            __syncthreads();
-            if (threadIdx.x == 0) *(LAS unsigned*)(lds + QWORD_OFF) = atomicAdd(qh + x * 16, 1u);
-            __syncthreads();
-            const int idx = (int)*(LAS unsigned*)(lds + QWORD_OFF);
-            if (idx >= 68) break;
-            if (idx < 4) { const int bh = 2 * x + (idx & 1); if (idx < 2) hgrn_stream_unit(HB, LOGF, p.in[I_HNORM] + l * 512, CAT, lds, bh >> 2, bh & 3, 32, 64);
-                           else hgrn_stream_unit(HB, LOGF, p.in[I_HNORM] + l * 512, CAT, lds, bh >> 2, bh & 3, 0, 32); }
-            else { const int j = idx - 4, bh = 4 * x + (j & 3), qb = 15 - (j >> 2); attn_unit(Q, KN, KR, VT, CAT, lds, bh >> 3, bh & 7, qb); }
+    const bool has_conv = l + 1 < DEPTH;
+    bool conv_first = false;
+    if (has_conv) conv_first = q_pop(qr + x0 * 16, lds) < KCONV;
+    for (int pass = 0; pass < 2; ++pass) {
+        const bool do_conv = (pass == 0) == conv_first;
+        if (do_conv && !has_conv) continue;
+        for (int dx = 0; dx < 8; ++dx) {
+            const int x = (x0 + dx) & 7;
+            if (do_conv) {
+                const int ncv = (N_CONV_UNITS - x + 7) / 8;
+                for (;;) { const int idx = q_pop(qc + x * 16, lds); if (idx >= ncv) break; conv_unit(p, lds, l + 1, x + 8 * idx); }
+            } else {
+                for (;;) {
+                    const int idx = q_pop(qa + x * 16, lds); if (idx >= 66) break;
+                    if (idx < 2) { const int bh = 2 * x + idx; hgrn_seq_unit(HB, (const float*)(ws + WS_OH), (const float*)(ws + WS_HU), (const bf16_t*)(ws + WS_HQG), (const float*)(ws + WS_HDL), hng, CAT, lds, bh >> 2, bh & 3); }
+                    else { const int j = idx - 2, bh = 4 * x + (j & 3), qb = 15 - (j >> 2); attn_unit(Q, KN, KR, VT, CAT, lds, bh >> 3, bh & 7, qb); }
+                }
+            }
         }
     }
 }
 
 struct EpiOut {
     static constexpr bool PERM = false;
-    const float* xres; float* Y;
+    const float* xres; const bf16_t* xb; float* Y;
     DI void operator()(const f32x4 (&acc)[2][2][4][2], const g8::Unit& u, int wr, int wc, int fr, int fq) const {
         const int row0 = u.pm * 256 + wr * 64 + fr, col0 = u.pn * 256 + wc * 32 + 4 * fq;
 #pragma unroll
@@ -861,14 +972,16 @@
 #pragma unroll
                 for (int bj = 0; bj < 2; ++bj)
 #pragma unroll
-                    for (int n = 0; n < 2; ++n) { const int col = col0 + bj * 128 + 16 * n; const f32x4 x = *(const f32x4*)(xres + rb + col); *(f32x4*)(Y + rb + col) = x * ALPHA + acc[ai][bj][m][n]; }
+                    for (int n = 0; n < 2; ++n) { const int col = col0 + bj * 128 + 16 * n; f32x4 x;
+                        if (xres) x = *(const f32x4*)(xres + rb + col); else { const u32x2 r = *(const u32x2*)(xb + rb + col); x = (f32x4){bflo(r.x), bfhi(r.x), bflo(r.y), bfhi(r.y)}; }
+                        *(f32x4*)(Y + rb + col) = x * ALPHA + acc[ai][bj][m][n]; }
             }
     }
 };
 DI void phase_outproj(const Params& p, LAS unsigned char* lds, int bid, int G, int l) {
     unsigned char* ws = ows(p);
     g8::StaticSched S; S.init(ws + WS_CAT, (const bf16_t*)(ws + WS_WOUT) + (size_t)l * DM * DM, NT, DM, DM, DM, G, bid);
-    EpiOut E{l == 0 ? p.in[I_X] : p.out, (float*)(ws + WS_Y)};
+    EpiOut E{l == 0 ? pinT<false>(p, ws, I_X) : nullptr, (const bf16_t*)(ws + WS_XB), (float*)(ws + WS_Y)};
     g8::gemm_phase<EpiOut, g8::StaticSched, false>(lds, DM, DM, DM, S, E);
 }
 
@@ -882,11 +995,17 @@
     const float* RW = (const float*)(ws + WS_ROUTW) + (size_t)l * 48 * DM; const float* rc0 = (const float*)(ws + WS_ROUTC) + (l * 2 + 0) * 48; const float* rc1 = rc0 + 48;
     unsigned* cnt = (unsigned*)(ws + WS_CTL) + CW_CNT + l * 32 * 16;
     int* TOK = (int*)(ws + WS_TOK); int* ROUTE = (int*)(ws + WS_ROUTE);
-    const f32x4 gg = *(const f32x4*)(p.in[I_LN1G] + l * DM + 4 * tid), bb = *(const f32x4*)(p.in[I_LN1B] + l * DM + 4 * tid);
+    const f32x4 gg = *(const f32x4*)(pinT<false>(p, ws, I_LN1G) + l * DM + 4 * tid), bb = *(const f32x4*)(pinT<false>(p, ws, I_LN1B) + l * DM + 4 * tid);
     LAS float* PART = (LAS float*)(lds + L1_PART); LAS float* STAT = (LAS float*)(lds + L1_STAT); LAS float* LG = (LAS float*)(lds + L1_LG);
     for (int task = bid; task < NT / 16; task += G) {
         const int r0 = task * 16;
-        f32x4 xr[16];
+        f32x4 xr[16], wbuf[8][3];
+        const float* wp = RW + (size_t)fr * DM + 256 * wave + 4 * fq;
+        asm volatile("" : "+v"(wp));
+#pragma unroll
+        for (int s2 = 0; s2 < 8; ++s2)
+#pragma unroll
+            for (int n = 0; n < 3; ++n) wbuf[s2][n] = *(const f32x4*)(wp + (size_t)(16 * n) * DM + 16 * s2);
 #pragma unroll
         for (int i = 0; i < 16; ++i) xr[i] = *(const f32x4*)(Y + (size_t)(r0 + i) * DM + 4 * tid);
         __syncthreads();
@@ -906,14 +1025,22 @@
 #pragma unroll
         for (int n = 0; n < 3; ++n) acc[n] = (f32x4){0.f, 0.f, 0.f, 0.f};
         const LAS unsigned char* ap = lds + fr * L1_RS + (256 * wave + 4 * fq) * 4;
-        const float* wp = RW + (size_t)fr * DM + 256 * wave + 4 * fq;
-#pragma unroll 4
-        for (int s2 = 0; s2 < 16; ++s2) {
-            const f32x4 xa = *(const LAS f32x4*)(ap + 64 * s2);
-#pragma unroll
-            for (int n = 0; n < 3; ++n) { const f32x4 wb = *(const f32x4*)(wp + (size_t)(16 * n) * DM + 16 * s2);
-#pragma unroll
-                for (int i = 0; i < 4; ++i) acc[n] = __builtin_amdgcn_mfma_f32_16x16x4f32(xa[i], wb[i], acc[n], 0, 0, 0); }
+#pragma unroll
+        for (int hf = 0; hf < 2; ++hf) {
+            if (hf == 1) {
+#pragma unroll
+                for (int s2 = 0; s2 < 8; ++s2)
+#pragma unroll
+                    for (int n = 0; n < 3; ++n) wbuf[s2][n] = *(const f32x4*)(wp + (size_t)(16 * n) * DM + 16 * (8 + s2));
+            }
+#pragma unroll
+            for (int s2 = 0; s2 < 8; ++s2) {
+                const f32x4 xa = *(const LAS f32x4*)(ap + 64 * (8 * hf + s2));
+#pragma unroll
+                for (int n = 0; n < 3; ++n)
+#pragma unroll
+                    for (int i = 0; i < 4; ++i) acc[n] = __builtin_amdgcn_mfma_f32_16x16x4f32(xa[i], wbuf[s2][n][i], acc[n], 0, 0, 0);
+            }
         }
 #pragma unroll
         for (int n = 0; n < 3; ++n)
@@ -955,8 +1082,8 @@
 #pragma unroll
         for (int i = 0; i < 16; ++i) {
             const float mean = STAT[2 * i], rstd = STAT[2 * i + 1];
-            const f32x4 y = (xr[i] - mean) * rstd * gg + bb;
-            *(f32x4*)(Y + (size_t)(r0 + i) * DM + 4 * tid) = y;
+            const f32x4 xv = *(const LAS f32x4*)(lds + i * L1_RS + tid * 16);
+            const f32x4 y = (xv - mean) * rstd * gg + bb;
             *(u32x2*)(X1B + (size_t)(r0 + i) * DM + 4 * tid) = (u32x2){pk2(y.x, y.y), pk2(y.z, y.w)};
         }
     }
@@ -975,9 +1102,18 @@
 template <int NCT_SHIFT> struct MoeSched {
     const char* A; const char* Bt; const int* TOK; LAS const int* mc; LAS const int* mp; size_t bexp, btile, atile; int G, c;
     DI bool next(int i, g8::Unit& u) const {
-        const int L = i * G + c, T = mp[32]; if (L >= (T << NCT_SHIFT)) return false;
-        const int rt = L >> NCT_SHIFT, ct = L & ((1 << NCT_SHIFT) - 1); int e = 0;
-        for (int j = 1; j < 32; ++j) if (mp[j] <= rt) e = j;
+        int rt, ct, e = 0;
+        if (G == 256) {
+            const int x = c & 7, slot = c >> 3, t0 = mp[4 * x], nt = mp[4 * x + 4] - t0, L = i * 32 + slot;
+            if (L >= (nt << NCT_SHIFT)) return false;
+            rt = t0 + (L >> NCT_SHIFT); ct = L & ((1 << NCT_SHIFT) - 1);
+            e = 4 * x;
+            for (int j = 4 * x + 1; j < 4 * x + 4; ++j) if (mp[j] <= rt) e = j;
+        } else {
+            const int L = i * G + c, T = mp[32]; if (L >= (T << NCT_SHIFT)) return false;
+            rt = L >> NCT_SHIFT; ct = L & ((1 << NCT_SHIFT) - 1);
+            for (int j = 1; j < 32; ++j) if (mp[j] <= rt) e = j;
+        }
         u.pm = rt; u.pn = ct; u.x0 = e; u.x1 = rt - mp[e];
         u.a = A + (size_t)rt * atile; u.b = Bt + (size_t)e * bexp + (size_t)ct * btile; return true;
     }
@@ -1039,8 +1175,8 @@
     moe_tables(p, lds, l);
     LAS const int* mp = (LAS const int*)(lds + MOE_LDS_OFF) + 32;
     const int tid = otid(), lane = tid & 63, wave = tid >> 6;
-    const float* X1 = (const float*)(ws + WS_Y); const bf16_t* YB = (const bf16_t*)(ws + WS_YB); const int* ROUTE = (const int*)(ws + WS_ROUTE);
-    const float* g = p.in[I_LN2G] + l * DM; const float* bt = p.in[I_LN2B] + l * DM;
+    const bf16_t* X1B = (const bf16_t*)(ws + WS_X1B); const bf16_t* YB = (const bf16_t*)(ws + WS_YB); const int* ROUTE = (const int*)(ws + WS_ROUTE);
+    const float* g = pinT<false>(p, ws, I_LN2G) + l * DM; const float* bt = pinT<false>(p, ws, I_LN2B) + l * DM;
     float* out = p.out; bf16_t* XB = (bf16_t*)(ws + WS_XB);
     for (int row = bid * 8 + wave; row < NT; row += G * 8) {
         const int* rp = ROUTE + (size_t)row * 8;
@@ -1050,7 +1186,7 @@
 #pragma unroll
         for (int j = 0; j < 8; ++j) {
             const int col = 4 * lane + 256 * j;
-            const f32x4 x = *(const f32x4*)(X1 + (size_t)row * DM + col);
+            const u32x2 xr_ = *(const u32x2*)(X1B + (size_t)row * DM + col); const f32x4 x = {bflo(xr_.x), bfhi(xr_.x), bflo(xr_.y), bfhi(xr_.y)};
             const u32x2 a = *(const u32x2*)(YB + s0 * DM + col), b = *(const u32x2*)(YB + s1 * DM + col);
             const f32x4 ya = {bflo(a.x), bfhi(a.x), bflo(a.y), bfhi(a.y)}, yb = {bflo(b.x), bfhi(b.x), bflo(b.y), bfhi(b.y)};
             v[j] = x * ALPHA + (ya * g0 + yb * g1);
@@ -1064,8 +1200,8 @@
         for (int j = 0; j < 8; ++j) {
             const int col = 4 * lane + 256 * j;
             const f32x4 y = v[j] * rstd * *(const f32x4*)(g + col) + *(const f32x4*)(bt + col);
-            *(f32x4*)(out + (size_t)row * DM + col) = y;
-            *(u32x2*)(XB + (size_t)row * DM + col) = (u32x2){pk2(y.x, y.y), pk2(y.z, y.w)};
+            if (l == DEPTH - 1) *(f32x4*)(out + (size_t)row * DM + col) = y;
+            else *(u32x2*)(XB + (size_t)row * DM + col) = (u32x2){pk2(y.x, y.y), pk2(y.z, y.w)};
         }
     }
 }
@@ -1113,10 +1249,11 @@
 }
 
 __device__ __forceinline__ void xcd_barrier(const XcdBarrier& b) {
+    __attribute__((address_space(1))) unsigned* barp = (__attribute__((address_space(1))) unsigned*)b.bar; asm volatile("" : "+s"(barp));
     asm volatile("s_waitcnt vmcnt(0)" ::: "memory");
     __syncthreads();
     if (threadIdx.x == 0) {
-        unsigned* bar = b.bar;
+        unsigned* bar = (unsigned*)barp;
         __builtin_amdgcn_s_waitcnt(0);
         unsigned nloc = b.st[0], nx = b.st[1];
         if (nloc == 0u) { xcd_barrier_complete(bar, xb_xcc_id(), nloc, nx); b.st[0] = nloc; b.st[1] = nx; }
@@ -1170,8 +1307,9 @@
     for (int l = 0; l < DEPTH; ++l) {
         for (int r_ = 0; r_ < REP_INP; ++r_) { OPQ(); phase_inproj(p, lds, bid, G, l); }
         xcd_barrier(bar);
-        for (int r_ = 0; r_ < REP_KS; ++r_) { OPQ(); phase_krope(p, bid, G, l);
-        OPQ(); phase_sgu(p, lds, bid, G, l); }
+        for (int r_ = 0; r_ < REP_KS; ++r_) { OPQ(); phase_krope(p, lds, bid, G, l);
+        OPQ(); phase_sgu(p, lds, bid, G, l);
+        OPQ(); phase_hgrn_local(p, lds, bid, G, l); }
         __syncthreads();
         OPQ(); phase_mla_proj(p, lds, bid, G, l);
         xcd_barrier(bar);
```

Result: faster. 5.818 ms (-12.2%).
